# Kernel optimization log

Hardware: AMD Instinct MI355X
Metric: run time of the kernel (lower is better)

The kernel has to match this reference:

```python
"""Two-layer interleaved hybrid decoder trunk (causal).

Layer 0: macaron half-step SwiGLU -> Griffin recurrent block (RG-LRU) -> macaron half-step SwiGLU.
Layer 1: macaron half-step SwiGLU -> LongNet-style mixture of dilated sliding-window attentions
         (QK-norm, shared T5 relative-position bias, groups merged by softmax denominators) -> half-step SwiGLU.
Input  x: (BATCH, SEQ, D_MODEL) float32.  Output: (BATCH, SEQ, D_MODEL).
"""
import math
import jax, jax.numpy as jnp
from jax import lax

D_MODEL = 1024
BATCH = 8
SEQ = 2048
DEPTH = 2

N_MIXERS = 2
N_A_LAYERS = (DEPTH + 1) // 2
N_B_LAYERS = DEPTH // 2
RMS_EPS = 1e-6

D_FF = 2816
FFN_RES = 0.5

D_RNN = 1280
N_RNN_BLOCKS = 10
RNN_BLOCK = D_RNN // N_RNN_BLOCKS
CONV_WIDTH = 4
LRU_C = 8.0

HEAD_DIM = 64
HEADS_PER_GROUP = D_MODEL // HEAD_DIM
DILATION_GROUPS = ((128, 1), (512, 4), (2048, 16))
N_GROUPS = len(DILATION_GROUPS)
N_ATT_HEADS = N_GROUPS * HEADS_PER_GROUP
QKV_WIDTH = 3 * N_ATT_HEADS * HEAD_DIM
ATT_OUT_WIDTH = HEADS_PER_GROUP * HEAD_DIM
N_BUCKETS = 32
MAX_DISTANCE = 2048


def rms_norm(x, g):
    xf = x.astype(jnp.float32)
    y = xf * lax.rsqrt(jnp.mean(xf * xf, axis=-1, keepdims=True) + RMS_EPS)
    return (y * g.astype(jnp.float32)).astype(x.dtype)


def swiglu(x, w_in, w_out):
    gate, up = jnp.split(x @ w_in, 2, axis=-1)
    return (jax.nn.silu(gate) * up) @ w_out


def rglru_mixer(x, w_in, conv_w, conv_b, w_a, b_a, w_x, b_x, lam, w_out):
    B, S, _ = x.shape
    gate, u = jnp.split(x @ w_in, 2, axis=-1)
    up = jnp.pad(u, ((0, 0), (CONV_WIDTH - 1, 0), (0, 0)))
    conv = conv_b
    for k in range(CONV_WIDTH):
        conv = conv + up[:, k:k + S] * conv_w[k]
    uf = conv.astype(jnp.float32)
    ub = uf.reshape(B, S, N_RNN_BLOCKS, RNN_BLOCK)
    r = jax.nn.sigmoid(jnp.einsum('bsnc,ncd->bsnd', ub, w_a.astype(jnp.float32)).reshape(B, S, D_RNN) + b_a.astype(jnp.float32))
    i = jax.nn.sigmoid(jnp.einsum('bsnc,ncd->bsnd', ub, w_x.astype(jnp.float32)).reshape(B, S, D_RNN) + b_x.astype(jnp.float32))
    log_a = -LRU_C * r * jax.nn.softplus(-lam.astype(jnp.float32))
    a = jnp.exp(log_a)
    b = jnp.sqrt(-jnp.expm1(2.0 * log_a)) * (i * uf)

    def combine(left, right):
        a1, b1 = left
        a2, b2 = right
        return a1 * a2, a2 * b1 + b2

    _, h = lax.associative_scan(combine, (a, b), axis=1)
    y = h.astype(x.dtype) * jax.nn.gelu(gate)
    return y @ w_out


def t5_causal_bucket(dist):
    max_exact = N_BUCKETS // 2
    n = jnp.maximum(dist, 0)
    nf = jnp.maximum(n, 1).astype(jnp.float32)
    large = max_exact + (jnp.log(nf / max_exact) / math.log(MAX_DISTANCE / max_exact) * (N_BUCKETS - max_exact)).astype(jnp.int32)
    large = jnp.minimum(large, N_BUCKETS - 1)
    return jnp.where(n < max_exact, n, large)


def dilated_group(q, k, v, bias_tbl, window, dilation):
    B, S, H, Dh = q.shape
    d = dilation
    blk = window // dilation
    span = d * blk
    Sp = ((S + span - 1) // span) * span
    pad = ((0, 0), (0, Sp - S), (0, 0), (0, 0))
    L = Sp // d
    nb = L // blk

    def to_sub(t):
        t = jnp.pad(t, pad).reshape(B, L, d, H, Dh).transpose(0, 2, 1, 3, 4)
        return t.reshape(B, d, nb, blk, H, Dh)

    def with_prev(t):
        prev = jnp.pad(t, ((0, 0), (0, 0), (1, 0), (0, 0), (0, 0), (0, 0)))[:, :, :-1]
        return jnp.concatenate([prev, t], axis=3)

    qs = to_sub(q).astype(jnp.float32)
    ks = with_prev(to_sub(k)).astype(jnp.float32)
    vs = with_prev(to_sub(v))
    scores = jnp.einsum('brnqhc,brnkhc->brnhqk', qs, ks) * (HEAD_DIM ** -0.5)

    qi = jnp.arange(blk)[:, None]
    kj = jnp.arange(2 * blk)[None, :]
    dist = qi - kj + blk
    band = (dist >= 0) & (dist <= blk)
    key_exists = (jnp.arange(nb)[:, None, None] > 0) | (kj[None] >= blk)
    mask = (band[None] & key_exists)[:, None]
    bias = bias_tbl.astype(jnp.float32)[t5_causal_bucket(dist * d)].transpose(2, 0, 1)
    scores = jnp.where(mask, scores + bias, -jnp.inf)
    lse = jax.nn.logsumexp(scores, axis=-1)
    p = jnp.exp(scores - lse[..., None])
    o = jnp.einsum('brnhqk,brnkhc->brnqhc', p, vs.astype(jnp.float32))
    o = o.reshape(B, d, L, H, Dh).transpose(0, 2, 1, 3, 4).reshape(B, Sp, H, Dh)[:, :S]
    lse = lse.transpose(0, 1, 2, 4, 3).reshape(B, d, L, H).transpose(0, 2, 1, 3).reshape(B, Sp, H)[:, :S]
    return o, lse


def dilated_attention(x, w_qkv, q_gain, k_gain, rel_bias, w_o):
    B, S, _ = x.shape
    qkv = (x @ w_qkv).reshape(B, S, 3, N_GROUPS, HEADS_PER_GROUP, HEAD_DIM)
    q = rms_norm(qkv[:, :, 0], q_gain)
    k = rms_norm(qkv[:, :, 1], k_gain)
    v = qkv[:, :, 2]
    outs, lses = [], []
    for g, (window, dilation) in enumerate(DILATION_GROUPS):
        tbl = rel_bias[:, g * HEADS_PER_GROUP:(g + 1) * HEADS_PER_GROUP]
        o, lse = dilated_group(q[:, :, g], k[:, :, g], v[:, :, g], tbl, window, dilation)
        outs.append(o)
        lses.append(lse)
    wts = jax.nn.softmax(jnp.stack(lses, axis=0), axis=0)
    o = jnp.einsum('gbsh,gbshc->bshc', wts, jnp.stack(outs, axis=0))
    return o.reshape(B, S, ATT_OUT_WIDTH).astype(x.dtype) @ w_o


def setup_inputs(seed: int = 0) -> dict:
    key = jax.random.key(seed)
    ks = jax.random.split(key, 24)
    nrm = jax.random.normal
    f32 = jnp.float32
    x = nrm(ks[0], (BATCH, SEQ, D_MODEL), f32)
    norm_g = 1.0 + 0.05 * nrm(ks[1], (DEPTH, 3, D_MODEL), f32)
    ffn_w_in = nrm(ks[2], (DEPTH, 2, D_MODEL, 2 * D_FF), f32) * D_MODEL ** -0.5
    ffn_w_out = nrm(ks[3], (DEPTH, 2, D_FF, D_MODEL), f32) * D_FF ** -0.5
    rnn_w_in = nrm(ks[4], (N_A_LAYERS, D_MODEL, 2 * D_RNN), f32) * D_MODEL ** -0.5
    rnn_conv_w = nrm(ks[5], (N_A_LAYERS, CONV_WIDTH, D_RNN), f32) * CONV_WIDTH ** -0.5
    rnn_conv_b = 0.02 * nrm(ks[6], (N_A_LAYERS, D_RNN), f32)
    rnn_w_a = nrm(ks[7], (N_A_LAYERS, N_RNN_BLOCKS, RNN_BLOCK, RNN_BLOCK), f32) * RNN_BLOCK ** -0.5
    rnn_b_a = 0.02 * nrm(ks[8], (N_A_LAYERS, D_RNN), f32)
    rnn_w_x = nrm(ks[9], (N_A_LAYERS, N_RNN_BLOCKS, RNN_BLOCK, RNN_BLOCK), f32) * RNN_BLOCK ** -0.5
    rnn_b_x = 0.02 * nrm(ks[10], (N_A_LAYERS, D_RNN), f32)
    a_c = jax.random.uniform(ks[11], (N_A_LAYERS, D_RNN), f32, 0.9, 0.999)
    a_base = a_c ** (1.0 / LRU_C)
    rnn_lambda = jnp.log(a_base) - jnp.log1p(-a_base)
    rnn_w_out = nrm(ks[12], (N_A_LAYERS, D_RNN, D_MODEL), f32) * D_RNN ** -0.5
    att_w_qkv = nrm(ks[13], (N_B_LAYERS, D_MODEL, QKV_WIDTH), f32) * D_MODEL ** -0.5
    att_q_gain = 1.0 + 0.05 * nrm(ks[14], (N_B_LAYERS, HEAD_DIM), f32)
    att_k_gain = 1.0 + 0.05 * nrm(ks[15], (N_B_LAYERS, HEAD_DIM), f32)
    att_w_o = nrm(ks[16], (N_B_LAYERS, ATT_OUT_WIDTH, D_MODEL), f32) * ATT_OUT_WIDTH ** -0.5
    rel_bias = 0.5 * nrm(ks[17], (N_BUCKETS, N_ATT_HEADS), f32)
    return {'x': x, 'norm_g': norm_g, 'ffn_w_in': ffn_w_in, 'ffn_w_out': ffn_w_out,
            'rnn_w_in': rnn_w_in, 'rnn_conv_w': rnn_conv_w, 'rnn_conv_b': rnn_conv_b,
            'rnn_w_a': rnn_w_a, 'rnn_b_a': rnn_b_a, 'rnn_w_x': rnn_w_x, 'rnn_b_x': rnn_b_x,
            'rnn_lambda': rnn_lambda, 'rnn_w_out': rnn_w_out,
            'att_w_qkv': att_w_qkv, 'att_q_gain': att_q_gain, 'att_k_gain': att_k_gain,
            'att_w_o': att_w_o, 'rel_bias': rel_bias}


def reference(x, norm_g, ffn_w_in, ffn_w_out, rnn_w_in, rnn_conv_w, rnn_conv_b,
              rnn_w_a, rnn_b_a, rnn_w_x, rnn_b_x, rnn_lambda, rnn_w_out,
              att_w_qkv, att_q_gain, att_k_gain, att_w_o, rel_bias):
    for layer in range(DEPTH):
        g = norm_g[layer]
        x = x + FFN_RES * swiglu(rms_norm(x, g[0]), ffn_w_in[layer, 0], ffn_w_out[layer, 0])
        h = rms_norm(x, g[1])
        j = layer // N_MIXERS
        if layer % N_MIXERS == 0:
            x = x + rglru_mixer(h, rnn_w_in[j], rnn_conv_w[j], rnn_conv_b[j], rnn_w_a[j], rnn_b_a[j],
                                rnn_w_x[j], rnn_b_x[j], rnn_lambda[j], rnn_w_out[j])
        else:
            x = x + dilated_attention(h, att_w_qkv[j], att_q_gain[j], att_k_gain[j], rel_bias, att_w_o[j])
        x = x + FFN_RES * swiglu(rms_norm(x, g[2]), ffn_w_in[layer, 1], ffn_w_out[layer, 1])
    return x
```

## Files before the change

kernel.hip:

```cpp
#include <hip/hip_runtime.h>
#include <cstdio>
#include <cstdint>

#ifndef SINGLE_LAUNCH
#define SINGLE_LAUNCH 1
#define DUP_MASK 0u
#define DUP_N 1
#endif

namespace pg8 {
#define PG8_LAS __attribute__((address_space(3)))
typedef unsigned short bf16_t;
typedef short bf16x8 __attribute__((ext_vector_type(8)));
typedef float f32x4 __attribute__((ext_vector_type(4)));
typedef unsigned u32x4 __attribute__((ext_vector_type(4)));
constexpr int BM = 256, BK = 64, HALF = 128, HTB = HALF * BK * 2, STAGE_BYTES = 8 * HTB, NXCD = 8, WGM = 8;

__host__ __device__ __forceinline__ int lds_byte(int r, int c) { const int st = (r >> 4) * 2 + (c >> 5), rr = r & 15, cc = c & 31, ob = rr * 64 + cc * 2; return st * 1024 + (ob ^ (((ob >> 9) & 1) << 5)); }
__host__ __device__ __forceinline__ void stage_rc(int b, int& R, int& C) { const int st = b / 1024, sb = b % 1024, swz = sb ^ (((sb >> 9) & 1) << 5); R = (st >> 1) * 16 + swz / 64; C = (st & 1) * 32 + (swz % 64) / 2; }
__host__ __device__ __forceinline__ int perm32(int rho) { const int n = rho >> 4, i = rho & 15; return 8 * (i >> 2) + 4 * n + (i & 3); }

struct Unit { int pm, pn; };
struct Gemm { const bf16_t* A; const bf16_t* Bt; int M, N, K; };

struct StaticOrder {
    int nM, nN, nwg, G, c;
    __host__ __device__ void init(int M, int N, int G_, int c_) { nM = M / BM; nN = N / BM; nwg = nM * nN; G = G_; c = c_; }
    __host__ __device__ bool next(int i, Unit& u) const {
        const long L = (long)i * G + c; if (L >= nwg) return false;
        int wgid = (int)L; { const int q = nwg / NXCD, r = nwg % NXCD, xcd = wgid % NXCD, off = wgid / NXCD; wgid = (xcd < r ? xcd * (q + 1) : r * (q + 1) + (xcd - r) * q) + off; }
        const int nig = WGM * nN, gid = wgid / nig, fm = gid * WGM, gsz = (nM - fm) < WGM ? (nM - fm) : WGM;
        u.pm = fm + ((wgid % nig) % gsz); u.pn = (wgid % nig) / gsz; return true;
    }
    __device__ __forceinline__ void a_ready(const Unit&) const {}
    __device__ __forceinline__ void done(const Unit&) const {}
};

__device__ __forceinline__ unsigned cvt_pk_bf16(float lo, float hi) { unsigned r; asm volatile("v_cvt_pk_bf16_f32 %0, %1, %2" : "=v"(r) : "v"(lo), "v"(hi)); return r; }

template <class Epi, class Sched, bool ALIGN_EPI = false, bool SP2 = false>
__device__ __forceinline__ void gemm_phase(PG8_LAS unsigned char* lds, const Gemm g, const Sched& S, const Epi& E) {
    int tid_ = threadIdx.x; asm volatile("" : "+v"(tid_));
    const int tid = tid_, wid = __builtin_amdgcn_readfirstlane(tid >> 6), lane = tid & 63, wr = wid >> 2, wc = wid & 3, fr = lane & 15, fq = lane >> 4;
    const int K = g.K, nt = K / BK;
    unsigned voffA[2], voffB[2];
#pragma unroll
    for (int i = 0; i < 2; ++i) { int R, C; stage_rc(tid * 16 + i * 8192, R, C); const int Rb = Epi::PERM ? ((R & ~31) + perm32(R & 31)) : R;
        voffA[i] = (unsigned)(R * K + C) * 2u; voffB[i] = (unsigned)(Rb * K + C) * 2u; }
    const size_t kstep = (size_t)(BK * 2);
    const size_t hstep = (size_t)HALF * K * 2;
    const size_t tstep = 2 * hstep;
    const unsigned ldsw = (unsigned)wid * 1024u;
    const int aoff = lds_byte(wr * 64 + fr, fq * 8), boff = lds_byte(wc * 32 + fr, fq * 8);
#define PG8_SA(b, h) (((b) * 2 + (h)) * HTB)
#define PG8_SB(b, h) ((4 + (b) * 2 + (h)) * HTB)
#define PG8_STAGE(bufoff, gbase, voff) do { _Pragma("unroll") for (int _i = 0; _i < 2; ++_i) \
        __builtin_amdgcn_global_load_lds((const unsigned*)((const char*)(gbase) + (voff)[_i]), (PG8_LAS unsigned*)(lds + (bufoff) + ldsw + _i * 8192), 16, 0, 0); } while (0)
#define PG8_LDA(dst, b, h) do { _Pragma("unroll") for (int m = 0; m < 4; ++m) _Pragma("unroll") for (int k = 0; k < 2; ++k) dst[m][k] = *(const PG8_LAS bf16x8*)(lds + PG8_SA(b, h) + aoff + m * 2048 + k * 1024); } while (0)
#define PG8_LDB(dst, b, h) do { _Pragma("unroll") for (int n = 0; n < 2; ++n) _Pragma("unroll") for (int k = 0; k < 2; ++k) dst[n][k] = *(const PG8_LAS bf16x8*)(lds + PG8_SB(b, h) + boff + n * 2048 + k * 1024); } while (0)
#define PG8_MMA(ai, bj, At, Bt) do { __builtin_amdgcn_s_setprio(1); _Pragma("unroll") for (int m = 0; m < 4; ++m) _Pragma("unroll") for (int n = 0; n < 2; ++n) _Pragma("unroll") for (int k = 0; k < 2; ++k) \
        acc[ai][bj][m][n] = __builtin_amdgcn_mfma_f32_16x16x32_bf16(Bt[n][k], At[m][k], acc[ai][bj][m][n], 0, 0, 0); __builtin_amdgcn_s_setprio(0); } while (0)
#define PG8_WAIT_V(n) asm volatile("s_waitcnt vmcnt(" #n ")" ::: "memory")
#define PG8_WAIT_L(n) asm volatile("s_waitcnt lgkmcnt(" #n ")" ::: "memory")
#define PG8_BAR __builtin_amdgcn_s_barrier()
#define PG8_SCHED __builtin_amdgcn_sched_barrier(0)
    Unit cur, nxt; int ui = 0;
    if (!S.next(0, cur)) return;
    f32x4 acc[2][2][4][2];
#pragma unroll
    for (int a = 0; a < 2; ++a)
#pragma unroll
        for (int b = 0; b < 2; ++b)
#pragma unroll
            for (int m = 0; m < 4; ++m)
#pragma unroll
                for (int n = 0; n < 2; ++n) acc[a][b][m][n] = (f32x4){0.f, 0.f, 0.f, 0.f};
    bf16x8 At[4][2], B0[2][2], B1[2][2];
    const char* cA = (const char*)g.A + (size_t)cur.pm * tstep; const char* cB = (const char*)g.Bt + (size_t)cur.pn * tstep;
    S.a_ready(cur);
    if constexpr (SP2) {
        PG8_STAGE(PG8_SB(0, 0), cB, voffB); PG8_STAGE(PG8_SB(0, 1), cB + hstep, voffB); PG8_STAGE(PG8_SA(0, 0), cA, voffA); PG8_STAGE(PG8_SA(0, 1), cA + hstep, voffA);
        if (wr == 1) PG8_BAR;
        PG8_WAIT_V(2); PG8_BAR;
        PG8_STAGE(PG8_SB(1, 0), cB + kstep, voffB); PG8_STAGE(PG8_SA(1, 0), cA + kstep, voffA); PG8_STAGE(PG8_SB(1, 1), cB + hstep + kstep, voffB);
        PG8_WAIT_V(6); PG8_BAR;
    } else {
        PG8_STAGE(PG8_SB(0, 0), cB, voffB); PG8_STAGE(PG8_SA(0, 0), cA, voffA); PG8_STAGE(PG8_SB(0, 1), cB + hstep, voffB); PG8_STAGE(PG8_SA(0, 1), cA + hstep, voffA);
        if (wr == 1) PG8_BAR;
        PG8_WAIT_V(4); PG8_BAR;
        PG8_STAGE(PG8_SB(1, 0), cB + kstep, voffB); PG8_STAGE(PG8_SA(1, 0), cA + kstep, voffA); PG8_STAGE(PG8_SB(1, 1), cB + hstep + kstep, voffB);
        PG8_WAIT_V(6); PG8_BAR;
    }
    for (;;) {
        const bool has_next = S.next(ui + 1, nxt);
        const char* nA = has_next ? (const char*)g.A + (size_t)nxt.pm * tstep : cA; const char* nB = has_next ? (const char*)g.Bt + (size_t)nxt.pn * tstep : cB;
        for (int t = 0; t < nt; t += 2) {
            const bool last = (t == nt - 2);
            const char* a1 = cA + (size_t)(t + 1) * kstep;
            const char* a2 = last ? nA : cA + (size_t)(t + 2) * kstep; const char* b2 = last ? nB : cB + (size_t)(t + 2) * kstep;
            const char* a3 = a2 + kstep; const char* b3 = b2 + kstep;
            if (last && has_next) S.a_ready(nxt);
            if constexpr (SP2) {
            PG8_LDB(B0, 0, 0); PG8_LDB(B1, 0, 1); PG8_SCHED; PG8_LDA(At, 0, 0); PG8_STAGE(PG8_SA(1, 1), a1 + hstep, voffA);
            PG8_WAIT_V(8); PG8_WAIT_L(0); PG8_BAR; PG8_MMA(0, 0, At, B0); PG8_MMA(0, 1, At, B1); PG8_BAR; PG8_SCHED;
            PG8_LDA(At, 0, 1); PG8_STAGE(PG8_SB(0, 0), b2, voffB); PG8_STAGE(PG8_SB(0, 1), b2 + hstep, voffB); PG8_STAGE(PG8_SA(0, 0), a2, voffA);
            PG8_WAIT_V(8); PG8_WAIT_L(0); PG8_BAR; PG8_MMA(1, 0, At, B0); PG8_MMA(1, 1, At, B1); PG8_BAR; PG8_SCHED;
            PG8_LDB(B0, 1, 0); PG8_LDB(B1, 1, 1); PG8_SCHED; PG8_LDA(At, 1, 0); PG8_STAGE(PG8_SA(0, 1), a2 + hstep, voffA);
            PG8_WAIT_V(8); PG8_WAIT_L(0); PG8_BAR; PG8_MMA(0, 0, At, B0); PG8_MMA(0, 1, At, B1); PG8_BAR; PG8_SCHED;
            PG8_LDA(At, 1, 1); PG8_STAGE(PG8_SB(1, 0), b3, voffB); PG8_STAGE(PG8_SB(1, 1), b3 + hstep, voffB); PG8_STAGE(PG8_SA(1, 0), a3, voffA);
            PG8_WAIT_V(8); PG8_WAIT_L(0); PG8_BAR; PG8_MMA(1, 0, At, B0); PG8_MMA(1, 1, At, B1); PG8_BAR; PG8_SCHED;
            } else {
            PG8_LDB(B0, 0, 0); PG8_SCHED; PG8_LDA(At, 0, 0); PG8_STAGE(PG8_SA(1, 1), a1 + hstep, voffA);
            PG8_WAIT_L(8); PG8_BAR; PG8_WAIT_L(0); PG8_MMA(0, 0, At, B0); PG8_BAR; PG8_SCHED;
            PG8_LDB(B1, 0, 1); PG8_STAGE(PG8_SB(0, 0), b2, voffB);
            PG8_BAR; PG8_WAIT_L(0); PG8_MMA(0, 1, At, B1); PG8_BAR;
            PG8_LDA(At, 0, 1); PG8_STAGE(PG8_SA(0, 0), a2, voffA);
            PG8_BAR; PG8_WAIT_L(0); PG8_MMA(1, 0, At, B0); PG8_BAR; PG8_SCHED;
            PG8_STAGE(PG8_SB(0, 1), b2 + hstep, voffB);
            PG8_WAIT_V(6); PG8_BAR; PG8_MMA(1, 1, At, B1); PG8_BAR;
            PG8_LDB(B0, 1, 0); PG8_SCHED; PG8_LDA(At, 1, 0); PG8_STAGE(PG8_SA(0, 1), a2 + hstep, voffA);
            PG8_WAIT_L(8); PG8_BAR; PG8_WAIT_L(0); PG8_MMA(0, 0, At, B0); PG8_BAR; PG8_SCHED;
            PG8_LDB(B1, 1, 1); PG8_STAGE(PG8_SB(1, 0), b3, voffB);
            PG8_BAR; PG8_WAIT_L(0); PG8_MMA(0, 1, At, B1); PG8_BAR;
            PG8_LDA(At, 1, 1); PG8_STAGE(PG8_SA(1, 0), a3, voffA);
            PG8_BAR; PG8_WAIT_L(0); PG8_MMA(1, 0, At, B0); PG8_BAR; PG8_SCHED;
            PG8_STAGE(PG8_SB(1, 1), b3 + hstep, voffB);
            PG8_WAIT_V(6); PG8_BAR; PG8_MMA(1, 1, At, B1); PG8_BAR;
            }
        }
        if constexpr (ALIGN_EPI) { if (wr == 0) PG8_BAR; }
        E(acc, cur, wr, wc, fr, fq); S.done(cur);
        if (!has_next) break;
#pragma unroll
        for (int a = 0; a < 2; ++a)
#pragma unroll
            for (int b = 0; b < 2; ++b)
#pragma unroll
                for (int m = 0; m < 4; ++m)
#pragma unroll
                    for (int n = 0; n < 2; ++n) acc[a][b][m][n] = (f32x4){0.f, 0.f, 0.f, 0.f};
        cur = nxt; cA = nA; cB = nB; ++ui;
        if constexpr (ALIGN_EPI) { if (wr == 1) PG8_BAR; }
    }
    PG8_WAIT_V(0);
    if constexpr (!ALIGN_EPI) { if (wr == 0) PG8_BAR; }
    PG8_BAR;
#undef PG8_SA
#undef PG8_SB
#undef PG8_STAGE
#undef PG8_LDA
#undef PG8_LDB
#undef PG8_MMA
#undef PG8_WAIT_V
#undef PG8_WAIT_L
#undef PG8_BAR
#undef PG8_SCHED
}
}

constexpr int BATCH = 8, SEQ = 2048, D = 1024, M = BATCH * SEQ;
constexpr int FF = 2816, DRNN = 1280, NBLK = 10, RBLK = 128, CONVW = 4;
constexpr int NHEAD = 16, HD = 64, NGRP = 3, NQKV = 9216;
constexpr float RMS_EPS = 1e-6f;
constexpr float LOG2E = 1.4426950408889634f;
constexpr int NWAVES = 8;

typedef unsigned short bf16;
typedef unsigned v4u __attribute__((ext_vector_type(4)));
typedef unsigned v2u __attribute__((ext_vector_type(2)));
typedef float f32x4 __attribute__((ext_vector_type(4)));
#define GAS __attribute__((address_space(1)))
#define LAS __attribute__((address_space(3)))
typedef GAS unsigned gu32;
#define RLX_AGENT __ATOMIC_RELAXED, __HIP_MEMORY_SCOPE_AGENT
#define LDS_WAIT() asm volatile("s_waitcnt lgkmcnt(0)" ::: "memory")

constexpr size_t MiB = 1u << 20;
constexpr size_t WS_CTL = 0, CTL_ZERO_BYTES = 1 * MiB;
constexpr size_t WS_SSQ = 1 * MiB;
constexpr size_t WS_BIAS = 2 * MiB;
constexpr size_t WS_XB = 3 * MiB;
constexpr size_t WS_WO = 35 * MiB;
constexpr size_t WS_WQKV = 37 * MiB;
constexpr size_t WS_QKV = 55 * MiB;
constexpr size_t QKV_SLAB = (size_t)M * 1024 * 2;
constexpr size_t WS_LSE = 343 * MiB;
constexpr size_t WS_END = 346 * MiB;
constexpr size_t WS_WIN0 = 55 * MiB, WS_WOUT0 = 66 * MiB, WS_WIN1 = 72 * MiB, WS_WOUT1 = 83 * MiB, WS_WIN2 = 89 * MiB, WS_WOUT2 = 100 * MiB;
constexpr size_t WS_WRIN = 106 * MiB, WS_WROUT = 111 * MiB, WS_WA = 114 * MiB, WS_WX = 114 * MiB + 512 * 1024;
constexpr size_t WS_ACT = 115 * MiB;
constexpr size_t WS_G = 203 * MiB, WS_U = 243 * MiB, WS_Y = 283 * MiB;
constexpr size_t WS_ATT = WS_QKV + 3 * QKV_SLAB;
constexpr size_t WS_WIN3 = WS_QKV + 6 * QKV_SLAB, WS_WOUT3 = WS_WIN3 + 11 * MiB;
constexpr size_t WS_ACT3 = WS_QKV;
static_assert(WS_Y + (size_t)M * DRNN * 2 <= WS_LSE && WS_ACT + (size_t)M * FF * 2 <= WS_G && WS_WX + 327680 <= WS_ACT, "ws map");
static_assert(WS_QKV + 9 * QKV_SLAB == WS_LSE && WS_LSE + (size_t)3 * M * 16 * 4 <= WS_END, "ws map");
constexpr int CW_BAR = 4096;

constexpr int RING_BYTES = 131072, LDSCTL_OFF = RING_BYTES, MISC_OFF = LDSCTL_OFF + 320;
constexpr int LDS_BYTES = 147456;

#define XB_TMO      128
#define XB_XCNT(j)  (256  + 64 * (j))
#define XB_XSUB(j)  (1280 + 64 * (j))
#define XB_XGEN(j)  (2304 + 64 * (j))
#define XB_TOP      3328
#define XB_TOPGEN   3392
#define XCD_BAR_WORDS 3456
#define XB_SPIN_CAP (1u << 18)
__device__ __forceinline__ unsigned xb_ld(unsigned* p)              { return __hip_atomic_load(p, __ATOMIC_RELAXED, __HIP_MEMORY_SCOPE_AGENT); }
__device__ __forceinline__ unsigned xb_add(unsigned* p, unsigned v) { return __hip_atomic_fetch_add(p, v, __ATOMIC_RELAXED, __HIP_MEMORY_SCOPE_AGENT); }
__device__ __forceinline__ unsigned xb_xcc_id() { return (unsigned)__builtin_amdgcn_s_getreg((3 << 11) | 20) & 0xFu; }
#define XB_SPIN(cond, bar) do { unsigned _sp = 0; while (cond) { __builtin_amdgcn_s_sleep(1); \
    if ((++_sp & 255u) == 0u) { if (xb_ld(&(bar)[XB_TMO])) break; if (_sp > XB_SPIN_CAP) { atomicAdd(&(bar)[XB_TMO], 1u); break; } } } } while (0)
struct XcdBarrier { unsigned* bar; unsigned x; volatile LAS unsigned* st; };
__device__ __forceinline__ XcdBarrier xcd_barrier_post(unsigned* bar, volatile LAS unsigned* st) {
    XcdBarrier b; b.bar = bar; b.x = xb_xcc_id(); b.st = st;
    if (threadIdx.x == 0) (void)xb_add(&bar[XB_XCNT(b.x)], 1u);
    return b;
}
__device__ __forceinline__ void xcd_barrier_complete(unsigned* bar, unsigned x, unsigned& nloc, unsigned& nx) {
    const unsigned G = gridDim.x * gridDim.y * gridDim.z;
    unsigned sum, cnt, mine, sp = 0u;
    for (;;) {
        sum = 0u; cnt = 0u; mine = 0u;
#pragma unroll
        for (unsigned j = 0; j < 16; ++j) { const unsigned c = xb_ld(&bar[XB_XCNT(j)]); sum += c; cnt += (c > 0u) ? 1u : 0u; mine = (j == x) ? c : mine; }
        if (sum == G) break;
        __builtin_amdgcn_s_sleep(1);
        if ((++sp & 255u) == 0u) { if (xb_ld(&bar[XB_TMO])) break; if (sp > XB_SPIN_CAP) { atomicAdd(&bar[XB_TMO], 1u); break; } }
    }
    nloc = mine > 0u ? mine : 1u; nx = cnt > 0u ? cnt : 1u;
}
__device__ __forceinline__ void xcd_barrier(const XcdBarrier& b) {
    asm volatile("s_waitcnt vmcnt(0)" ::: "memory");
    __syncthreads();
    if (threadIdx.x == 0) {
        unsigned* bar = b.bar;
        __builtin_amdgcn_s_waitcnt(0);
        unsigned nloc = b.st[0], nx = b.st[1];
        if (nloc == 0u) { xcd_barrier_complete(bar, b.x, nloc, nx); b.st[0] = nloc; b.st[1] = nx; }
        const unsigned old = xb_add(&bar[XB_XSUB(b.x)], 1u);
        const unsigned gen = old / nloc;
        if (old + 1u == (gen + 1u) * nloc) {
            __builtin_amdgcn_fence(__ATOMIC_RELEASE, "agent");
            asm volatile("s_waitcnt vmcnt(0)" ::: "memory");
            const unsigned og = xb_add(&bar[XB_TOP], 1u);
            const unsigned tg = og / nx;
            if (og + 1u == (tg + 1u) * nx) xb_add(&bar[XB_TOPGEN], 1u);
            else XB_SPIN(xb_ld(&bar[XB_TOPGEN]) == tg, bar);
            __builtin_amdgcn_fence(__ATOMIC_ACQUIRE, "agent");
            xb_add(&bar[XB_XGEN(b.x)], 1u);
            asm volatile("s_waitcnt vmcnt(0)" ::: "memory");
        } else {
            XB_SPIN(xb_ld(&bar[XB_XGEN(b.x)]) == gen, bar);
            __builtin_amdgcn_fence(__ATOMIC_ACQUIRE, "agent");
            asm volatile("s_waitcnt vmcnt(0)" ::: "memory");
        }
    }
    __syncthreads();
}

__device__ __forceinline__ unsigned f2bf(float f) { unsigned u = __builtin_bit_cast(unsigned, f); return (u + 0x7fffu + ((u >> 16) & 1u)) >> 16; }
__device__ __forceinline__ unsigned pk2(float lo, float hi) { return f2bf(lo) | (f2bf(hi) << 16); }
__device__ __forceinline__ float bf_lo(unsigned w) { return __builtin_bit_cast(float, w << 16); }
__device__ __forceinline__ float bf_hi(unsigned w) { return __builtin_bit_cast(float, w & 0xffff0000u); }
__device__ __forceinline__ float bf2f(bf16 v) { return __builtin_bit_cast(float, (unsigned)v << 16); }
__device__ __forceinline__ float wave_sum(float v) {
#pragma unroll
    for (int o = 1; o < 64; o <<= 1) v += __shfl_xor(v, o);
    return v;
}
__device__ __forceinline__ float fast_sigmoid(float x) { return __builtin_amdgcn_rcpf(1.f + __builtin_amdgcn_exp2f(-LOG2E * x)); }
__device__ __forceinline__ float row_rstd(const float* ssq, int row) {
    const f32x4* p = (const f32x4*)(ssq + (size_t)row * 16); const f32x4 a = p[0], b = p[1], c = p[2], d = p[3];
    const float s = ((a.x + a.y) + (a.z + a.w)) + ((b.x + b.y) + (b.z + b.w)) + ((c.x + c.y) + (c.z + c.w)) + ((d.x + d.y) + (d.z + d.w));
    return rsqrtf(s * (1.0f / D) + RMS_EPS);
}

__device__ __forceinline__ void rows_rstd(const float* ssq, int row0  , int fq, float (&rs)[2][4]) {
    f32x4 part[2][4];
#pragma unroll
    for (int ai = 0; ai < 2; ++ai)
#pragma unroll
        for (int m = 0; m < 4; ++m) part[ai][m] = *(const f32x4*)(ssq + (size_t)(row0 + ai * 128 + m * 16) * 16 + 4 * fq);
#pragma unroll
    for (int ai = 0; ai < 2; ++ai)
#pragma unroll
        for (int m = 0; m < 4; ++m) { float t = (part[ai][m][0] + part[ai][m][1]) + (part[ai][m][2] + part[ai][m][3]); t += __shfl_xor(t, 16); t += __shfl_xor(t, 32);
            rs[ai][m] = rsqrtf(t * (1.0f / D) + RMS_EPS); }
}
using pg8::Unit;
struct EpiSwiGLU {
    static constexpr bool PERM = true;
    const float* ssq; bf16* act;
    __device__ __forceinline__ void operator()(const f32x4 (&acc)[2][2][4][2], const Unit& u, int wr, int wc, int fr, int fq) const {
        float rsv[2][4]; rows_rstd(ssq, u.pm * 256 + wr * 64 + fr, fq, rsv);
#pragma unroll
        for (int ai = 0; ai < 2; ++ai)
#pragma unroll
            for (int m = 0; m < 4; ++m) {
                const int row = u.pm * 256 + ai * 128 + wr * 64 + m * 16 + fr;
                const float rs = rsv[ai][m];
                float v[8];
#pragma unroll
                for (int n = 0; n < 2; ++n)
#pragma unroll
                    for (int e = 0; e < 4; ++e) { const float g = acc[ai][0][m][n][e] * rs, up = acc[ai][1][m][n][e] * rs; v[n * 4 + e] = g * fast_sigmoid(g) * up; }
                v4u w; w.x = pg8::cvt_pk_bf16(v[0], v[1]); w.y = pg8::cvt_pk_bf16(v[2], v[3]); w.z = pg8::cvt_pk_bf16(v[4], v[5]); w.w = pg8::cvt_pk_bf16(v[6], v[7]);
                *(v4u*)(act + (size_t)row * FF + u.pn * 128 + wc * 32 + 8 * fq) = w;
            }
    }
};
struct EpiRes {
    static constexpr bool PERM = true;
    const float* xin; float* xout; bf16* xb; float* ssq; float scale;
    __device__ __forceinline__ void operator()(const f32x4 (&acc)[2][2][4][2], const Unit& u, int wr, int wc, int fr, int fq) const {
#pragma unroll
        for (int ai = 0; ai < 2; ++ai) {
            f32x4 xv[4][2][2];
#pragma unroll
            for (int m = 0; m < 4; ++m)
#pragma unroll
                for (int bj = 0; bj < 2; ++bj) { const size_t off = (size_t)(u.pm * 256 + ai * 128 + wr * 64 + m * 16 + fr) * D + u.pn * 256 + bj * 128 + wc * 32 + 8 * fq;
                    xv[m][bj][0] = *(const f32x4*)(xin + off); xv[m][bj][1] = *(const f32x4*)(xin + off + 4); }
#pragma unroll
            for (int m = 0; m < 4; ++m) {
                const int row = u.pm * 256 + ai * 128 + wr * 64 + m * 16 + fr;
                float ss = 0.f;
#pragma unroll
                for (int bj = 0; bj < 2; ++bj) {
                    const size_t off = (size_t)row * D + u.pn * 256 + bj * 128 + wc * 32 + 8 * fq;
                    const f32x4 y0 = xv[m][bj][0] + acc[ai][bj][m][0] * scale, y1 = xv[m][bj][1] + acc[ai][bj][m][1] * scale;
                    *(f32x4*)(xout + off) = y0; *(f32x4*)(xout + off + 4) = y1;
                    v4u w; w.x = pg8::cvt_pk_bf16(y0[0], y0[1]); w.y = pg8::cvt_pk_bf16(y0[2], y0[3]); w.z = pg8::cvt_pk_bf16(y1[0], y1[1]); w.w = pg8::cvt_pk_bf16(y1[2], y1[3]);
                    *(v4u*)(xb + off) = w;
                    ss += (y0[0] * y0[0] + y0[1] * y0[1]) + (y0[2] * y0[2] + y0[3] * y0[3]) + (y1[0] * y1[0] + y1[1] * y1[1]) + (y1[2] * y1[2] + y1[3] * y1[3]);
                }
                ss += __shfl_xor(ss, 16); ss += __shfl_xor(ss, 32);
                if (fq == 0) ssq[(size_t)row * 16 + u.pn * 4 + wc] = ss;
            }
            asm volatile("" ::: "memory");
        }
    }
};
struct EpiRnnIn {
    static constexpr bool PERM = true;
    const float* ssq; bf16* Gb; bf16* Ub;
    __device__ __forceinline__ void operator()(const f32x4 (&acc)[2][2][4][2], const Unit& u, int wr, int wc, int fr, int fq) const {
        const bool is_gate = u.pn < 5; bf16* dstb = is_gate ? Gb : Ub; const int pc = is_gate ? u.pn : u.pn - 5;
        float rsv[2][4]; rows_rstd(ssq, u.pm * 256 + wr * 64 + fr, fq, rsv);
#pragma unroll
        for (int ai = 0; ai < 2; ++ai)
#pragma unroll
            for (int m = 0; m < 4; ++m) {
                const int row = u.pm * 256 + ai * 128 + wr * 64 + m * 16 + fr;
                const float rs = rsv[ai][m];
#pragma unroll
                for (int bj = 0; bj < 2; ++bj) {
                    float v[8];
#pragma unroll
                    for (int n = 0; n < 2; ++n)
#pragma unroll
                        for (int e = 0; e < 4; ++e) { float x = acc[ai][bj][m][n][e] * rs;
                            if (is_gate) { const float z = 1.5957691216057308f * (x + 0.044715f * x * x * x); x = x * fast_sigmoid(z); }
                            v[n * 4 + e] = x; }
                    v4u w; w.x = pg8::cvt_pk_bf16(v[0], v[1]); w.y = pg8::cvt_pk_bf16(v[2], v[3]); w.z = pg8::cvt_pk_bf16(v[4], v[5]); w.w = pg8::cvt_pk_bf16(v[6], v[7]);
                    *(v4u*)(dstb + (size_t)row * DRNN + pc * 256 + bj * 128 + wc * 32 + 8 * fq) = w;
                }
            }
    }
};
struct EpiQKV {
    static constexpr bool PERM = true;
    const float* ssq; const float* qgain; const float* kgain; bf16* qkv;
    __device__ __forceinline__ void operator()(const f32x4 (&acc)[2][2][4][2], const Unit& u, int wr, int wc, int fr, int fq) const {
        const int hs = u.pn * 4 + wc, kind = hs / 48, gh = hs - kind * 48, g = gh >> 4, h = gh & 15, l2d = 2 * g;
        const float* gain = (kind == 0) ? qgain : kgain; const float gsc = (kind == 0) ? 0.125f * LOG2E : 1.f;
        bf16* slab = qkv + (size_t)(kind * 3 + g) * ((size_t)M * 1024);
        float rsv[2][4]; rows_rstd(ssq, u.pm * 256 + wr * 64 + fr, fq, rsv);
        f32x4 gv[2][2];
#pragma unroll
        for (int bj = 0; bj < 2; ++bj)
#pragma unroll
            for (int n = 0; n < 2; ++n) { gv[bj][n] = (f32x4){1.f, 1.f, 1.f, 1.f}; if (kind < 2) gv[bj][n] = *(const f32x4*)(gain + 32 * bj + 8 * fq + 4 * n) * gsc; }
#pragma unroll
        for (int ai = 0; ai < 2; ++ai)
#pragma unroll
            for (int m = 0; m < 4; ++m) {
                const int row = u.pm * 256 + ai * 128 + wr * 64 + m * 16 + fr;
                const float rs = rsv[ai][m];
                f32x4 v[2][2]; float ss = 0.f;
#pragma unroll
                for (int bj = 0; bj < 2; ++bj)
#pragma unroll
                    for (int n = 0; n < 2; ++n) { v[bj][n] = acc[ai][bj][m][n] * rs; const f32x4 t = v[bj][n]; ss += (t[0] * t[0] + t[1] * t[1]) + (t[2] * t[2] + t[3] * t[3]); }
                ss += __shfl_xor(ss, 16); ss += __shfl_xor(ss, 32);
                const float rn = (kind < 2) ? rsqrtf(ss * (1.0f / HD) + RMS_EPS) : 1.f;
                const int b = row >> 11, t = row & 2047, rres = t & ((1 << l2d) - 1), l = t >> l2d, L = 2048 >> l2d;
                bf16* dst = slab + ((size_t)(b * 16 + h) * 2048 + rres * L + l) * 64 + 8 * fq;
#pragma unroll
                for (int bj = 0; bj < 2; ++bj) {
                    const f32x4 a0 = v[bj][0] * gv[bj][0] * rn, a1 = v[bj][1] * gv[bj][1] * rn;
                    v4u w; w.x = pg8::cvt_pk_bf16(a0[0], a0[1]); w.y = pg8::cvt_pk_bf16(a0[2], a0[3]); w.z = pg8::cvt_pk_bf16(a1[0], a1[1]); w.w = pg8::cvt_pk_bf16(a1[2], a1[3]);
                    *(v4u*)(dst + 32 * bj) = w;
                }
            }
    }
};

struct Args { const float* in[18]; float* out; unsigned char* ws; int ph_lo, ph_hi; };
enum { I_X = 0, I_NORMG, I_FFN_WIN, I_FFN_WOUT, I_RNN_WIN, I_CONV_W, I_CONV_B, I_WA, I_BA, I_WX, I_BX, I_LAM, I_RNN_WOUT, I_WQKV, I_QGAIN, I_KGAIN, I_WO, I_RELB };

struct Ctx { LAS unsigned char* lds; int tid, lane, wave, G, vcu; unsigned char* ws; };

typedef short v4i16_t __attribute__((ext_vector_type(4)));
__device__ __forceinline__ v4i16_t vtr16(const LAS unsigned char* p) { return __builtin_amdgcn_ds_read_tr16_b64_v4i16((LAS v4i16_t*)p); }
enum { CM_NONE = 0, CM_FFN = 1, CM_QKV = 2 };
__device__ __forceinline__ int colmap(int mode, int vr) {
    if (mode == CM_FFN) { const int pn = vr >> 8, w = vr & 255; return (w >> 7) * FF + 128 * pn + (w & 127); }
    if (mode == CM_QKV) { const int pn = vr >> 8, w = vr & 255, bj = w >> 7, wc = (w >> 5) & 3, j = w & 31; return 256 * pn + 64 * wc + 32 * bj + j; }
    return vr;
}
__device__ __forceinline__ void transpose_item(const float* W, int K, int N, const float* gvec, bf16* WT, int mode, LAS unsigned char* scr, int item, int lane) {
    const int nblk = N / 64, kb = item / nblk, nb = item - kb * nblk, k0 = 64 * kb, vr0 = 64 * nb;
    const int col4 = lane & 15, rsub = lane >> 4, nsrc = colmap(mode, vr0 + 32 * (col4 >> 3)) + (col4 & 7) * 4;
    const float* src = W + (size_t)(k0 + rsub) * N + nsrc;
    f32x4 w[16];
#pragma unroll
    for (int i = 0; i < 16; ++i) w[i] = *(const GAS f32x4*)(src + (size_t)(4 * i) * N);
    if (gvec) {
#pragma unroll
        for (int i = 0; i < 16; ++i) w[i] = w[i] * gvec[k0 + 4 * i + rsub];
    }
#pragma unroll
    for (int i = 0; i < 16; ++i) { v2u p; p.x = pg8::cvt_pk_bf16(w[i][0], w[i][1]); p.y = pg8::cvt_pk_bf16(w[i][2], w[i][3]);
        *(LAS v2u*)(scr + (col4 >> 3) * 4096 + (4 * i + rsub) * 64 + (col4 & 7) * 8) = p; }
    const int q = (lane & 15) >> 2, p4 = lane & 3, gidx = lane >> 4;
#pragma unroll
    for (int r = 0; r < 8; ++r) { const int nb16 = r >> 1, kh = r & 1, kbase = 32 * kh + 8 * gidx;
        const LAS unsigned char* a = scr + (nb16 >> 1) * 4096 + (kbase + q) * 64 + ((nb16 & 1) * 16 + 4 * p4) * 2;
        const v4i16_t lo = vtr16(a), hi = vtr16(a + 4 * 64);
        v4u o; { const v2u l2 = __builtin_bit_cast(v2u, lo), h2 = __builtin_bit_cast(v2u, hi); o.x = l2.x; o.y = l2.y; o.z = h2.x; o.w = h2.y; }
        *(GAS v4u*)(WT + (size_t)(vr0 + nb16 * 16 + (lane & 15)) * K + k0 + kbase) = o; }
}
struct MatJob { const float* W; int K, N; const float* g; bf16* WT; int mode; };
__device__ __forceinline__ MatJob mat_job(const Ctx& C, const Args& a, int idx) {
    unsigned char* ws = C.ws; const float* ng = a.in[I_NORMG]; MatJob j;
    switch (idx) {
    case 0: j = MatJob{a.in[I_FFN_WIN] + (size_t)0 * D * 2 * FF, D, 2 * FF, ng + 0 * D, (bf16*)(ws + WS_WIN0), CM_FFN}; break;
    case 1: j = MatJob{a.in[I_FFN_WOUT] + (size_t)0 * FF * D, FF, D, nullptr, (bf16*)(ws + WS_WOUT0), CM_NONE}; break;
    case 2: j = MatJob{a.in[I_RNN_WIN], D, 2 * DRNN, ng + 1 * D, (bf16*)(ws + WS_WRIN), CM_NONE}; break;
    case 3: j = MatJob{a.in[I_RNN_WOUT], DRNN, D, nullptr, (bf16*)(ws + WS_WROUT), CM_NONE}; break;
    case 4: j = MatJob{a.in[I_FFN_WIN] + (size_t)1 * D * 2 * FF, D, 2 * FF, ng + 2 * D, (bf16*)(ws + WS_WIN1), CM_FFN}; break;
    case 5: j = MatJob{a.in[I_FFN_WOUT] + (size_t)1 * FF * D, FF, D, nullptr, (bf16*)(ws + WS_WOUT1), CM_NONE}; break;
    case 6: j = MatJob{a.in[I_FFN_WIN] + (size_t)2 * D * 2 * FF, D, 2 * FF, ng + 3 * D, (bf16*)(ws + WS_WIN2), CM_FFN}; break;
    case 7: j = MatJob{a.in[I_FFN_WOUT] + (size_t)2 * FF * D, FF, D, nullptr, (bf16*)(ws + WS_WOUT2), CM_NONE}; break;
    case 8: j = MatJob{a.in[I_WQKV], D, NQKV, ng + 4 * D, (bf16*)(ws + WS_WQKV), CM_QKV}; break;
    case 9: j = MatJob{a.in[I_WO], D, D, nullptr, (bf16*)(ws + WS_WO), CM_NONE}; break;
    case 10: j = MatJob{a.in[I_FFN_WIN] + (size_t)3 * D * 2 * FF, D, 2 * FF, ng + 5 * D, (bf16*)(ws + WS_WIN3), CM_FFN}; break;
    default: j = MatJob{a.in[I_FFN_WOUT] + (size_t)3 * FF * D, FF, D, nullptr, (bf16*)(ws + WS_WOUT3), CM_NONE}; break;
    }
    return j;
}
__device__ __forceinline__ void convert_mats(const Ctx& C, const Args& a, int first, int last) {
    LAS unsigned char* scr = C.lds + C.wave * 8192;
    const int gw = C.vcu * NWAVES + C.wave, NGW = C.G * NWAVES;
    int base = 0;
    for (int mi = first; mi < last; ++mi) {
        const MatJob j = mat_job(C, a, mi); const int cnt = (j.K / 64) * (j.N / 64);
        int it = (gw - base) % NGW; if (it < 0) it += NGW;
        for (; it < cnt; it += NGW) transpose_item(j.W, j.K, j.N, j.g, j.WT, j.mode, scr, it, C.lane);
        base += cnt;
    }
}
__device__ __forceinline__ int t5_bucket(int n) {
    if (n < 16) return n;
    int b = 16;
    b += (n >= 22) + (n >= 30) + (n >= 40) + (n >= 54) + (n >= 73) + (n >= 99) + (n >= 134) + (n >= 182) + (n >= 246) + (n >= 332) + (n >= 450) + (n >= 609) + (n >= 825) + (n >= 1117) + (n >= 1513);
    return b;
}
__device__ __forceinline__ void p_prologue(const Ctx& C, const Args& a) {
    convert_mats(C, a, 0, 10);
    const int gw = C.vcu * NWAVES + C.wave, NGW = C.G * NWAVES;
    {   LAS unsigned char* scr = C.lds + C.wave * 8192;
        for (int it = gw; it < 2 * NBLK * 4; it += NGW) { const int which = it / (NBLK * 4), r = it % (NBLK * 4), blk = r >> 2, sub = r & 3;
            const float* W = (which ? a.in[I_WX] : a.in[I_WA]) + (size_t)blk * RBLK * RBLK; bf16* WT = (bf16*)(C.ws + (which ? WS_WX : WS_WA)) + (size_t)blk * RBLK * RBLK;
            transpose_item(W, RBLK, RBLK, nullptr, WT, CM_NONE, scr, sub, C.lane); } }
    const float* x = a.in[I_X]; bf16* xb = (bf16*)(C.ws + WS_XB); float* ssq = (float*)(C.ws + WS_SSQ);
    for (int m = gw; m < M; m += NGW) {
        const GAS f32x4* xr = (const GAS f32x4*)(x + (size_t)m * D) + C.lane; f32x4 v[4]; float s = 0.f;
#pragma unroll
        for (int j = 0; j < 4; ++j) { v[j] = xr[64 * j]; s += (v[j].x * v[j].x + v[j].y * v[j].y) + (v[j].z * v[j].z + v[j].w * v[j].w); }
        s = wave_sum(s);
        GAS v2u* o8 = (GAS v2u*)(xb + (size_t)m * D) + C.lane;
#pragma unroll
        for (int j = 0; j < 4; ++j) { v2u w; w.x = pk2(v[j].x, v[j].y); w.y = pk2(v[j].z, v[j].w); o8[64 * j] = w; }
        if (C.lane < 16) ssq[(size_t)m * 16 + C.lane] = (C.lane == 0) ? s : 0.f;
    }
    float* bt = (float*)(C.ws + WS_BIAS); const float* rb = a.in[I_RELB];
    for (int i = blockIdx.x * 512 + C.tid; i < 48 * 129; i += C.G * 512) { const int gh = i / 129, dist = i - gh * 129, g = gh >> 4;
        bt[gh * 132 + dist] = rb[t5_bucket(dist << (2 * g)) * 48 + gh] * LOG2E; }
}

typedef float f32x16 __attribute__((ext_vector_type(16)));
typedef short bf16x8v __attribute__((ext_vector_type(8)));
constexpr int RM_WB = 0, RM_WB_GATE = 64 * 272, RM_UF = 36864, RM_UF_ROW = 272, RM_CW = RM_UF + 256 * RM_UF_ROW, RM_CMP = RM_CW + 2560, RM_END = RM_CMP + 2 * 2 * 8 * 64 * 4;
static_assert(RM_WB + 2 * RM_WB_GATE <= RM_UF && RM_END <= RING_BYTES, "rnn-mid LDS map");
__device__ __forceinline__ bf16x8v pack8(const float (&v)[8]) {
    v4u w; w.x = pg8::cvt_pk_bf16(v[0], v[1]); w.y = pg8::cvt_pk_bf16(v[2], v[3]); w.z = pg8::cvt_pk_bf16(v[4], v[5]); w.w = pg8::cvt_pk_bf16(v[6], v[7]);
    return __builtin_bit_cast(bf16x8v, w);
}
__device__ __forceinline__ void p_rnn_mid(const Ctx& C, const Args& a) {
    const bf16* U = (const bf16*)(C.ws + WS_U); const bf16* Gb = (const bf16*)(C.ws + WS_G); bf16* Y = (bf16*)(C.ws + WS_Y);
    const bf16* WAb = (const bf16*)(C.ws + WS_WA); const bf16* WXb = (const bf16*)(C.ws + WS_WX);
    LAS unsigned char* L = C.lds;
    LAS float* CW = (LAS float*)(L + RM_CW); LAS float* CMP = (LAS float*)(L + RM_CMP);
    const int lane = C.lane, r32 = lane & 31, hh = lane >> 5, wave = C.wave, tid = C.tid;
    for (int item = blockIdx.x; item < BATCH * NBLK * 2; item += C.G) {
        const int b = item / (NBLK * 2), n = (item % (NBLK * 2)) >> 1, half = item & 1;
        __syncthreads();
#pragma unroll
        for (int p = 0; p < 4; ++p) { const int idx = p * 512 + tid, gate = idx >> 10, rem = idx & 1023, row = rem >> 4, c16 = rem & 15;
            const v4u w = *(const v4u*)((gate ? WXb : WAb) + (size_t)(n * 128 + 64 * half + row) * 128 + c16 * 8);
            *(LAS v4u*)(L + RM_WB + gate * RM_WB_GATE + row * 272 + c16 * 16) = w; }
        CW[tid] = a.in[I_CONV_W][(tid >> 7) * DRNN + n * 128 + (tid & 127)];
        if (tid < 128) CW[512 + tid] = a.in[I_CONV_B][n * 128 + tid];
        __syncthreads();
        float ba[2], bx[2], spl[2], Ht[2];
#pragma unroll
        for (int cb = 0; cb < 2; ++cb) { const int ch = n * 128 + 64 * half + 32 * cb + r32; ba[cb] = a.in[I_BA][ch]; bx[cb] = a.in[I_BX][ch];
            spl[cb] = -8.0f * LOG2E * log1pf(expf(-a.in[I_LAM][ch])); Ht[cb] = 0.f; }
        for (int tile = 0; tile < 8; ++tile) {
            const int tposw = tile * 256 + wave * 32;
            const size_t tok0 = (size_t)b * SEQ + tposw;
            bf16x8v af[8];
#pragma unroll
            for (int s = 0; s < 8; ++s) {
                const int c0 = 16 * s + 8 * hh; const bf16* up = U + (tok0 + r32) * DRNN + n * 128 + c0; const int tp = tposw + r32;
                v4u uu[4];
#pragma unroll
                for (int k = 0; k < 4; ++k) { uu[k] = (v4u){0u, 0u, 0u, 0u}; if (tp - (3 - k) >= 0) uu[k] = *(const v4u*)(up - (size_t)(3 - k) * DRNN); }
                float v[8];
                { const f32x4 b0 = *(const LAS f32x4*)(CW + 512 + c0), b1 = *(const LAS f32x4*)(CW + 512 + c0 + 4);
                  v[0] = b0[0]; v[1] = b0[1]; v[2] = b0[2]; v[3] = b0[3]; v[4] = b1[0]; v[5] = b1[1]; v[6] = b1[2]; v[7] = b1[3]; }
#pragma unroll
                for (int k = 0; k < 4; ++k) { const f32x4 w0 = *(const LAS f32x4*)(CW + k * 128 + c0), w1 = *(const LAS f32x4*)(CW + k * 128 + c0 + 4);
                    v[0] += w0[0] * bf_lo(uu[k].x); v[1] += w0[1] * bf_hi(uu[k].x); v[2] += w0[2] * bf_lo(uu[k].y); v[3] += w0[3] * bf_hi(uu[k].y);
                    v[4] += w1[0] * bf_lo(uu[k].z); v[5] += w1[1] * bf_hi(uu[k].z); v[6] += w1[2] * bf_lo(uu[k].w); v[7] += w1[3] * bf_hi(uu[k].w); }
                af[s] = pack8(v);
                if ((s >> 2) == half) { LAS float* d = (LAS float*)(L + RM_UF + (wave * 32 + r32) * RM_UF_ROW) + (c0 - 64 * half);
                    *(LAS f32x4*)d = (f32x4){v[0], v[1], v[2], v[3]}; *(LAS f32x4*)(d + 4) = (f32x4){v[4], v[5], v[6], v[7]}; }
            }
            f32x16 acc[2][2];
#pragma unroll
            for (int gt = 0; gt < 2; ++gt)
#pragma unroll
                for (int cb = 0; cb < 2; ++cb)
#pragma unroll
                    for (int e = 0; e < 16; ++e) acc[gt][cb][e] = 0.f;
#pragma unroll
            for (int s = 0; s < 8; ++s)
#pragma unroll
                for (int gt = 0; gt < 2; ++gt)
#pragma unroll
                    for (int cb = 0; cb < 2; ++cb) {
                        const bf16x8v bfr = *(const LAS bf16x8v*)(L + RM_WB + gt * RM_WB_GATE + (32 * cb + r32) * 272 + (16 * s + 8 * hh) * 2);
                        acc[gt][cb] = __builtin_amdgcn_mfma_f32_32x32x16_bf16(af[s], bfr, acc[gt][cb], 0, 0, 0);
                    }
            float gv[2][16];
#pragma unroll
            for (int cb = 0; cb < 2; ++cb)
#pragma unroll
                for (int e = 0; e < 16; ++e) {
                    const int tl = (e & 3) + 8 * (e >> 2) + 4 * hh;
                    const float uf = *((const LAS float*)(L + RM_UF + (wave * 32 + tl) * RM_UF_ROW) + 32 * cb + r32);
                    const float r = fast_sigmoid(acc[0][cb][e] + ba[cb]), ii = fast_sigmoid(acc[1][cb][e] + bx[cb]);
                    const float av = __builtin_amdgcn_exp2f(r * spl[cb]);
                    const float bv = __builtin_amdgcn_sqrtf(fmaxf(1.f - av * av, 0.f)) * (ii * uf);
                    acc[0][cb][e] = av; acc[1][cb][e] = bv;
                    gv[cb][e] = bf2f(Gb[(tok0 + tl) * DRNN + n * 128 + 64 * half + 32 * cb + r32]);
                }
            float A0[2][4], B0[2][4], A1[2][4], B1[2][4];
            const int par = tile & 1;
#pragma unroll
            for (int cb = 0; cb < 2; ++cb) {
                float Aw = 1.f, Bw = 0.f;
#pragma unroll
                for (int q = 0; q < 4; ++q) {
                    const float a0 = acc[0][cb][4 * q], a1 = acc[0][cb][4 * q + 1], a2 = acc[0][cb][4 * q + 2], a3 = acc[0][cb][4 * q + 3];
                    const float Ag = (a0 * a1) * (a2 * a3);
                    const float Bg = ((acc[1][cb][4 * q] * a1 + acc[1][cb][4 * q + 1]) * a2 + acc[1][cb][4 * q + 2]) * a3 + acc[1][cb][4 * q + 3];
                    const float pA = __shfl_xor(Ag, 32), pB = __shfl_xor(Bg, 32);
                    A0[cb][q] = hh ? pA : Ag; B0[cb][q] = hh ? pB : Bg; A1[cb][q] = hh ? Ag : pA; B1[cb][q] = hh ? Bg : pB;
                    Bw = Bw * A0[cb][q] + B0[cb][q]; Aw *= A0[cb][q]; Bw = Bw * A1[cb][q] + B1[cb][q]; Aw *= A1[cb][q];
                }
                if (hh == 0) { CMP[((par * 2 + 0) * 8 + wave) * 64 + 32 * cb + r32] = Aw; CMP[((par * 2 + 1) * 8 + wave) * 64 + 32 * cb + r32] = Bw; }
            }
            __syncthreads();
#pragma unroll
            for (int cb = 0; cb < 2; ++cb) {
                float h = Ht[cb], hin = 0.f;
#pragma unroll
                for (int v = 0; v < 8; ++v) { const float Av = CMP[((par * 2 + 0) * 8 + v) * 64 + 32 * cb + r32], Bv = CMP[((par * 2 + 1) * 8 + v) * 64 + 32 * cb + r32];
                    hin = (v == wave) ? h : hin; h = Av * h + Bv; }
                Ht[cb] = h;
                float hc = hin;
#pragma unroll
                for (int q = 0; q < 4; ++q) {
                    const float c0 = hc; hc = A0[cb][q] * hc + B0[cb][q]; const float c1 = hc; hc = A1[cb][q] * hc + B1[cb][q];
                    float hv = hh ? c1 : c0;
#pragma unroll
                    for (int i = 0; i < 4; ++i) { const int e = 4 * q + i; hv = acc[0][cb][e] * hv + acc[1][cb][e];
                        const int tl = (e & 3) + 8 * (e >> 2) + 4 * hh;
                        Y[(tok0 + tl) * DRNN + n * 128 + 64 * half + 32 * cb + r32] = (bf16)f2bf(hv * gv[cb][e]); }
                }
            }
        }
    }
}
constexpr int AT_EXT = 0, AT_VT = 1024;
__device__ __forceinline__ void p_attn(const Ctx& C, const bool dry) {
    bf16* QKV = (bf16*)(C.ws + WS_QKV); float* LSE = (float*)(C.ws + WS_LSE); const float* bt = (const float*)(C.ws + WS_BIAS);
    const size_t SLAB = (size_t)M * 1024;
    LAS float* ext = (LAS float*)(C.lds + AT_EXT);
    LAS unsigned char* vt = C.lds + AT_VT + C.wave * 4096;
    const int lane = C.lane, r32 = lane & 31, hh = lane >> 5, wave = C.wave, tid = C.tid;
    const int vtr_off = (4 * hh + ((lane & 15) >> 2)) * 64 + ((lane >> 4) & 1) * 32 + (lane & 3) * 8;
    for (int it = blockIdx.x; it < NGRP * BATCH * NHEAD * 8; it += C.G) {
        const int g = it >> 10, rem = it & 1023, bh = rem >> 3, chunk = (rem + (it >> 8)) & 7, l2d = 2 * g, L = SEQ >> l2d;
        const int llin0 = chunk * 256 + wave * 32, l0 = llin0 & (L - 1);
        bf16* qbase = QKV + (size_t)g * SLAB + ((size_t)bh * SEQ + llin0) * HD;
        const bf16* kres = qbase + 3 * SLAB - (size_t)l0 * HD; const bf16* vres = qbase + 6 * SLAB - (size_t)l0 * HD;
        __syncthreads();
        if (tid < 192) { const int dist = tid - 32; ext[tid] = (dist >= 0 && dist <= 128) ? bt[(g * 16 + (bh & 15)) * 132 + dist] : -1e30f; }
        __syncthreads();
        bf16x8v qf[4];
#pragma unroll
        for (int s = 0; s < 4; ++s) qf[s] = *(const bf16x8v*)(qbase + r32 * HD + 16 * s + 8 * hh);
        f32x16 o0, o1;
#pragma unroll
        for (int e = 0; e < 16; ++e) { o0[e] = 0.f; o1[e] = 0.f; }
        float mrow = -1e30f, lsum = 0.f;
        const int kb_lo = (l0 - 128) > 0 ? (l0 - 128) : 0;
        for (int kb = l0; kb >= kb_lo; kb -= 32) {
            const bf16* kblk = kres + (size_t)kb * HD; const bf16* vblk = vres + (size_t)kb * HD;
            v4u vv[4];
#pragma unroll
            for (int i = 0; i < 4; ++i) vv[i] = *(const v4u*)(vblk + (lane >> 1) * HD + (lane & 1) * 32 + 8 * i);
            bf16x8v kf[4];
#pragma unroll
            for (int s = 0; s < 4; ++s) kf[s] = *(const bf16x8v*)(kblk + r32 * HD + 16 * s + 8 * hh);
#pragma unroll
            for (int i = 0; i < 4; ++i) *(LAS v4u*)(vt + (lane & 1) * 2048 + (lane >> 1) * 64 + 16 * i) = vv[i];
            f32x16 p;
#pragma unroll
            for (int e = 0; e < 16; ++e) p[e] = 0.f;
#pragma unroll
            for (int s = 0; s < 4; ++s) p = __builtin_amdgcn_mfma_f32_32x32x16_bf16(kf[s], qf[s], p, 0, 0, 0);
            const int eb = l0 + r32 - kb - 4 * hh + 32;
            float bm = -1e30f;
#pragma unroll
            for (int e = 0; e < 16; ++e) { p[e] += ext[eb - ((e & 3) + 8 * (e >> 2))]; bm = fmaxf(bm, p[e]); }
            bm = fmaxf(bm, __shfl_xor(bm, 32));
            const float mn = fmaxf(mrow, bm), alpha = __builtin_amdgcn_exp2f(mrow - mn); mrow = mn;
            float ps = 0.f;
#pragma unroll
            for (int e = 0; e < 16; ++e) { p[e] = __builtin_amdgcn_exp2f(p[e] - mn); ps += p[e]; }
            lsum = lsum * alpha + ps;
#pragma unroll
            for (int e = 0; e < 16; ++e) { o0[e] *= alpha; o1[e] *= alpha; }
            bf16x8v pf[2];
#pragma unroll
            for (int s = 0; s < 2; ++s) { const float t8[8] = {p[8 * s], p[8 * s + 1], p[8 * s + 2], p[8 * s + 3], p[8 * s + 4], p[8 * s + 5], p[8 * s + 6], p[8 * s + 7]}; pf[s] = pack8(t8); }
#pragma unroll
            for (int s = 0; s < 2; ++s) {
                const v4i16_t a00 = vtr16(vt + 0 * 2048 + (16 * s) * 64 + vtr_off), a01 = vtr16(vt + 0 * 2048 + (16 * s + 8) * 64 + vtr_off);
                const v4i16_t a10 = vtr16(vt + 1 * 2048 + (16 * s) * 64 + vtr_off), a11 = vtr16(vt + 1 * 2048 + (16 * s + 8) * 64 + vtr_off);
                const bf16x8v va0 = (bf16x8v){a00[0], a00[1], a00[2], a00[3], a01[0], a01[1], a01[2], a01[3]};
                const bf16x8v va1 = (bf16x8v){a10[0], a10[1], a10[2], a10[3], a11[0], a11[1], a11[2], a11[3]};
                o0 = __builtin_amdgcn_mfma_f32_32x32x16_bf16(va0, pf[s], o0, 0, 0, 0);
                o1 = __builtin_amdgcn_mfma_f32_32x32x16_bf16(va1, pf[s], o1, 0, 0, 0);
            }
        }
        const float ltot = lsum + __shfl_xor(lsum, 32), inv = 1.f / ltot;
        bf16* orow = qbase + r32 * HD;
        if (!dry)
#pragma unroll
        for (int q = 0; q < 4; ++q) {
            v2u w0, w1;
            w0.x = pg8::cvt_pk_bf16(o0[4 * q] * inv, o0[4 * q + 1] * inv); w0.y = pg8::cvt_pk_bf16(o0[4 * q + 2] * inv, o0[4 * q + 3] * inv);
            w1.x = pg8::cvt_pk_bf16(o1[4 * q] * inv, o1[4 * q + 1] * inv); w1.y = pg8::cvt_pk_bf16(o1[4 * q + 2] * inv, o1[4 * q + 3] * inv);
            *(v2u*)(orow + 8 * q + 4 * hh) = w0; *(v2u*)(orow + 32 + 8 * q + 4 * hh) = w1;
        }
        if (hh == 0) { const int llin = llin0 + r32, rres = llin >> (11 - l2d), l = llin & (L - 1), t = (l << l2d) + rres, row = (bh >> 4) * SEQ + t;
            LSE[((size_t)g * M + row) * 16 + (bh & 15)] = mrow + log2f(ltot); }
    }
}
__device__ __forceinline__ void p_merge(const Ctx& C, const Args& a) {
    const bf16* QKV = (const bf16*)(C.ws + WS_QKV); const float* LSE = (const float*)(C.ws + WS_LSE); bf16* ATT = (bf16*)(C.ws + WS_ATT);
    for (int idx = blockIdx.x * 512 + C.tid; idx < M * 16 * 8; idx += C.G * 512) {
        const int ch = idx & 7, h = (idx >> 3) & 15, row = idx >> 7, b = row >> 11, t = row & 2047;
        float ls[3], mxl = -INFINITY;
#pragma unroll
        for (int g = 0; g < 3; ++g) { ls[g] = LSE[((size_t)g * M + row) * 16 + h]; mxl = fmaxf(mxl, ls[g]); }
        float acc[8], wsum = 0.f;
#pragma unroll
        for (int e = 0; e < 8; ++e) acc[e] = 0.f;
#pragma unroll
        for (int g = 0; g < 3; ++g) { const float w = exp2f(ls[g] - mxl); wsum += w; const int l2d = 2 * g, rres = t & ((1 << l2d) - 1), l = t >> l2d, L = SEQ >> l2d;
            const v4u v = *(const v4u*)(QKV + (size_t)g * ((size_t)M * 1024) + ((size_t)(b * 16 + h) * SEQ + rres * L + l) * HD + 8 * ch);
            acc[0] += w * bf_lo(v.x); acc[1] += w * bf_hi(v.x); acc[2] += w * bf_lo(v.y); acc[3] += w * bf_hi(v.y); acc[4] += w * bf_lo(v.z); acc[5] += w * bf_hi(v.z); acc[6] += w * bf_lo(v.w); acc[7] += w * bf_hi(v.w); }
        const float inv = 1.f / wsum; v4u o; o.x = pk2(acc[0] * inv, acc[1] * inv); o.y = pk2(acc[2] * inv, acc[3] * inv); o.z = pk2(acc[4] * inv, acc[5] * inv); o.w = pk2(acc[6] * inv, acc[7] * inv);
        *(v4u*)(ATT + (size_t)row * 1024 + h * 64 + 8 * ch) = o;
    }
    convert_mats(C, a, 10, 12);
}

enum { PH_PROLOGUE = 0, PH_FFN_IN_0, PH_FFN_OUT_0, PH_RNN_IN, PH_RNN_MID, PH_RNN_OUT, PH_FFN_IN_1, PH_FFN_OUT_1,
       PH_FFN_IN_2, PH_FFN_OUT_2, PH_QKV, PH_ATTN, PH_MERGE, PH_WO, PH_FFN_IN_3, PH_FFN_OUT_3, NPHASE };

__global__ void __launch_bounds__(NWAVES * 64, 2) fwd_kernel(Args args) {
    extern __shared__ __attribute__((aligned(16))) unsigned char lds_raw[];
    Ctx C; C.lds = (LAS unsigned char*)lds_raw; C.tid = threadIdx.x; C.lane = C.tid & 63; C.wave = __builtin_amdgcn_readfirstlane(C.tid >> 6);
    C.G = gridDim.x; { const int bx = blockIdx.x; C.vcu = (C.G % 8 == 0) ? (bx % 8) * (C.G / 8) + bx / 8 : bx; }
    C.ws = args.ws;
    volatile LAS unsigned* MISC = (volatile LAS unsigned*)(C.lds + MISC_OFF);
    for (int u = C.tid; u < (LDS_BYTES - LDSCTL_OFF) / 4; u += NWAVES * 64) ((LAS unsigned*)(C.lds + LDSCTL_OFF))[u] = 0u;
    __syncthreads();
    unsigned* ctl = (unsigned*)args.ws;
    XcdBarrier bar; bar.bar = ctl + CW_BAR; bar.x = 0; bar.st = nullptr;
    const bool multi = (args.ph_hi - args.ph_lo) > 1;
    if (multi) bar = xcd_barrier_post(ctl + CW_BAR, MISC + 8);
    unsigned char* ws = args.ws;
    float* ssq = (float*)(ws + WS_SSQ); bf16* xb = (bf16*)(ws + WS_XB);
    for (int ph = args.ph_lo; ph < args.ph_hi; ++ph) {
        for (int rep = ((DUP_MASK >> ph) & 1u) ? DUP_N : 0; rep >= 0; --rep) {
        const bool dry = rep > 0;
        { int t_ = threadIdx.x; asm volatile("" : "+v"(t_)); C.tid = t_; C.lane = t_ & 63; }
        switch (ph) {
        case PH_PROLOGUE: p_prologue(C, args); break;
        case PH_FFN_IN_0: case PH_FFN_IN_1: case PH_FFN_IN_2: case PH_FFN_IN_3: {
            const bf16* Bt = (const bf16*)(ws + (ph == PH_FFN_IN_0 ? WS_WIN0 : ph == PH_FFN_IN_1 ? WS_WIN1 : ph == PH_FFN_IN_2 ? WS_WIN2 : WS_WIN3));
            bf16* act = (bf16*)(ws + (ph == PH_FFN_IN_3 ? WS_ACT3 : WS_ACT));
            pg8::Gemm g{xb, Bt, M, 2 * FF, D}; pg8::StaticOrder S; S.init(M, 2 * FF, C.G, (int)blockIdx.x);
            EpiSwiGLU E{ssq, act};
            pg8::gemm_phase<EpiSwiGLU, pg8::StaticOrder, true, true>(C.lds, g, S, E);
        } break;
        case PH_FFN_OUT_0: case PH_FFN_OUT_1: case PH_FFN_OUT_2: case PH_FFN_OUT_3: case PH_RNN_OUT: case PH_WO: {
            const bf16* A; const bf16* Bt; int K; float scale = 0.5f; const float* xin = args.out;
            if (ph == PH_FFN_OUT_0) { A = (const bf16*)(ws + WS_ACT); Bt = (const bf16*)(ws + WS_WOUT0); K = FF; xin = args.in[I_X]; }
            else if (ph == PH_FFN_OUT_1) { A = (const bf16*)(ws + WS_ACT); Bt = (const bf16*)(ws + WS_WOUT1); K = FF; }
            else if (ph == PH_FFN_OUT_2) { A = (const bf16*)(ws + WS_ACT); Bt = (const bf16*)(ws + WS_WOUT2); K = FF; }
            else if (ph == PH_FFN_OUT_3) { A = (const bf16*)(ws + WS_ACT3); Bt = (const bf16*)(ws + WS_WOUT3); K = FF; }
            else if (ph == PH_RNN_OUT) { A = (const bf16*)(ws + WS_Y); Bt = (const bf16*)(ws + WS_WROUT); K = DRNN; scale = 1.f; }
            else { A = (const bf16*)(ws + WS_ATT); Bt = (const bf16*)(ws + WS_WO); K = D; scale = 1.f; }
            if (dry && ph != PH_FFN_OUT_0) scale = 0.f;
            pg8::Gemm g{A, Bt, M, D, K}; pg8::StaticOrder S; S.init(M, D, C.G, (int)blockIdx.x);
            EpiRes E{xin, args.out, xb, ssq, scale};
            pg8::gemm_phase<EpiRes, pg8::StaticOrder, false, true>(C.lds, g, S, E);
        } break;
        case PH_RNN_IN: {
            pg8::Gemm g{xb, (const bf16*)(ws + WS_WRIN), M, 2 * DRNN, D}; pg8::StaticOrder S; S.init(M, 2 * DRNN, C.G, (int)blockIdx.x);
            EpiRnnIn E{ssq, (bf16*)(ws + WS_G), (bf16*)(ws + WS_U)};
            pg8::gemm_phase<EpiRnnIn, pg8::StaticOrder, true, true>(C.lds, g, S, E);
        } break;
        case PH_RNN_MID: p_rnn_mid(C, args); break;
        case PH_QKV: {
            pg8::Gemm g{xb, (const bf16*)(ws + WS_WQKV), M, NQKV, D}; pg8::StaticOrder S; S.init(M, NQKV, C.G, (int)blockIdx.x);
            EpiQKV E{ssq, args.in[I_QGAIN], args.in[I_KGAIN], (bf16*)(ws + WS_QKV)};
            pg8::gemm_phase<EpiQKV, pg8::StaticOrder, true, true>(C.lds, g, S, E);
        } break;
        case PH_ATTN: p_attn(C, dry); break;
        case PH_MERGE: p_merge(C, args); break;
        default: break;
        }
        if (dry || ph + 1 < args.ph_hi) xcd_barrier(bar);
        }
    }
}

extern "C" void kernel_launch(void* const* d_in, const int* in_sizes, int n_in, void* d_out, int out_size, void* d_ws, size_t ws_size, hipStream_t stream) {
    static int grid = 0;
    if (grid == 0) {
        if (n_in != 18 || in_sizes[0] != M * D || out_size != M * D || ws_size < WS_END) { fprintf(stderr, "kernel_launch: unexpected shapes (n_in %d, in0 %d, out %d, ws %zu)\n", n_in, n_in > 0 ? in_sizes[0] : -1, out_size, ws_size); grid = -1; return; }
        int dev = 0, cus = 0, per_cu = 0;
        if (hipGetDevice(&dev) != hipSuccess || hipDeviceGetAttribute(&cus, hipDeviceAttributeMultiprocessorCount, dev) != hipSuccess) { fprintf(stderr, "kernel_launch: device query failed\n"); grid = -1; return; }
        if (hipFuncSetAttribute((const void*)fwd_kernel, hipFuncAttributeMaxDynamicSharedMemorySize, LDS_BYTES) != hipSuccess) { fprintf(stderr, "kernel_launch: hipFuncSetAttribute failed\n"); grid = -1; return; }
        if (hipOccupancyMaxActiveBlocksPerMultiprocessor(&per_cu, (const void*)fwd_kernel, NWAVES * 64, LDS_BYTES) != hipSuccess || per_cu < 1) { fprintf(stderr, "kernel_launch: occupancy query says %d blocks per CU\n", per_cu); (void)hipGetLastError(); grid = -1; return; }
        grid = cus;
    }
    if (grid < 0) return;
    if (hipMemsetAsync(d_ws, 0, CTL_ZERO_BYTES, stream) != hipSuccess) { fprintf(stderr, "kernel_launch: memset failed\n"); return; }
    Args a{};
    for (int i = 0; i < 18; ++i) a.in[i] = (const float*)d_in[i];
    a.out = (float*)d_out; a.ws = (unsigned char*)d_ws;
#if SINGLE_LAUNCH
    a.ph_lo = 0; a.ph_hi = NPHASE;
    hipLaunchKernelGGL(fwd_kernel, dim3(grid), dim3(NWAVES * 64), LDS_BYTES, stream, a);
#else
    for (int ph = 0; ph < NPHASE; ++ph) { a.ph_lo = ph; a.ph_hi = ph + 1; hipLaunchKernelGGL(fwd_kernel, dim3(grid), dim3(NWAVES * 64), LDS_BYTES, stream, a); }
#endif
}
```

Baseline: 1.973 ms.

## Precompute row rstd in LDS, software-pipeline attention loads, vectorize epilogues

GEMM epilogues now read per-row RMS scales from an LDS table filled once per phase, replacing repeated global partial-sum reads and shuffles. Q/K gains are also staged in LDS. The attention phase prefetches the next K/V block and the next work unit's Q/K/V into registers. It loads tiles row-coalesced, reshapes them through swizzled LDS, and writes output via LDS for coalesced stores. The bias table is preloaded for all heads once. RNN conv inputs are hoisted into one batch of loads, and the SwiGLU/GELU epilogues use packed two-wide math. These changes add register and LDS pressure and assume the per-block unit count fits the table size.

```diff
diff --git a/kernel.hip b/kernel.hip
--- a/kernel.hip
+++ b/kernel.hip
@@ -6,6 +6,7 @@
 #define SINGLE_LAUNCH 1
 #define DUP_MASK 0u
 #define DUP_N 1
+#define DUP_SKIP_EPI 0
 #endif
 
 namespace pg8 {
@@ -129,7 +130,7 @@
             }
         }
         if constexpr (ALIGN_EPI) { if (wr == 0) PG8_BAR; }
-        E(acc, cur, wr, wc, fr, fq); S.done(cur);
+        E(acc, cur, ui, wr, wc, fr, fq); S.done(cur);
         if (!has_next) break;
 #pragma unroll
         for (int a = 0; a < 2; ++a)
@@ -198,7 +199,9 @@
 constexpr int CW_BAR = 4096;
 
 constexpr int RING_BYTES = 131072, LDSCTL_OFF = RING_BYTES, MISC_OFF = LDSCTL_OFF + 320;
+constexpr int RSTD_OFF = RING_BYTES + 1024, RSTD_MAX_UNITS = 9, GAIN_OFF = RSTD_OFF + RSTD_MAX_UNITS * 256 * 4;
 constexpr int LDS_BYTES = 147456;
+static_assert(GAIN_OFF + 512 <= LDS_BYTES, "LDS map");
 
 #define XB_TMO      128
 #define XB_XCNT(j)  (256  + 64 * (j))
@@ -278,36 +281,37 @@
     return rsqrtf(s * (1.0f / D) + RMS_EPS);
 }
 
-__device__ __forceinline__ void rows_rstd(const float* ssq, int row0  , int fq, float (&rs)[2][4]) {
-    f32x4 part[2][4];
-#pragma unroll
-    for (int ai = 0; ai < 2; ++ai)
-#pragma unroll
-        for (int m = 0; m < 4; ++m) part[ai][m] = *(const f32x4*)(ssq + (size_t)(row0 + ai * 128 + m * 16) * 16 + 4 * fq);
-#pragma unroll
-    for (int ai = 0; ai < 2; ++ai)
-#pragma unroll
-        for (int m = 0; m < 4; ++m) { float t = (part[ai][m][0] + part[ai][m][1]) + (part[ai][m][2] + part[ai][m][3]); t += __shfl_xor(t, 16); t += __shfl_xor(t, 32);
-            rs[ai][m] = rsqrtf(t * (1.0f / D) + RMS_EPS); }
+typedef float f32x2 __attribute__((ext_vector_type(2)));
+template <class Sched> __device__ __forceinline__ void fill_rstd(LAS unsigned char* lds, const Sched& S, const float* ssq, int tid) {
+    LAS float* rt = (LAS float*)(lds + RSTD_OFF); pg8::Unit u;
+    for (int i = 0; i < RSTD_MAX_UNITS && S.next(i, u); ++i)
+        if ((tid >> 8) == (i & 1)) { const int r = tid & 255; rt[i * 256 + r] = row_rstd(ssq, u.pm * 256 + r); }
+    __syncthreads();
 }
 using pg8::Unit;
+__device__ __forceinline__ f32x2 silu_mul_pk(f32x2 g, f32x2 up) {
+    const f32x2 t = g * (-LOG2E); f32x2 e; e.x = __builtin_amdgcn_exp2f(t.x); e.y = __builtin_amdgcn_exp2f(t.y);
+    const f32x2 d = e + 1.0f; f32x2 r; r.x = __builtin_amdgcn_rcpf(d.x); r.y = __builtin_amdgcn_rcpf(d.y);
+    return (g * r) * up;
+}
 struct EpiSwiGLU {
     static constexpr bool PERM = true;
-    const float* ssq; bf16* act;
-    __device__ __forceinline__ void operator()(const f32x4 (&acc)[2][2][4][2], const Unit& u, int wr, int wc, int fr, int fq) const {
-        float rsv[2][4]; rows_rstd(ssq, u.pm * 256 + wr * 64 + fr, fq, rsv);
+    const LAS float* rtab; bf16* act; bool skip;
+    __device__ __forceinline__ void operator()(const f32x4 (&acc)[2][2][4][2], const Unit& u, int ui, int wr, int wc, int fr, int fq) const {
+        if (skip) return;
 #pragma unroll
         for (int ai = 0; ai < 2; ++ai)
 #pragma unroll
             for (int m = 0; m < 4; ++m) {
-                const int row = u.pm * 256 + ai * 128 + wr * 64 + m * 16 + fr;
-                const float rs = rsv[ai][m];
-                float v[8];
+                const int rl = ai * 128 + wr * 64 + m * 16 + fr, row = u.pm * 256 + rl;
+                const float rs = rtab[ui * 256 + rl];
+                f32x2 v[4];
 #pragma unroll
                 for (int n = 0; n < 2; ++n)
 #pragma unroll
-                    for (int e = 0; e < 4; ++e) { const float g = acc[ai][0][m][n][e] * rs, up = acc[ai][1][m][n][e] * rs; v[n * 4 + e] = g * fast_sigmoid(g) * up; }
-                v4u w; w.x = pg8::cvt_pk_bf16(v[0], v[1]); w.y = pg8::cvt_pk_bf16(v[2], v[3]); w.z = pg8::cvt_pk_bf16(v[4], v[5]); w.w = pg8::cvt_pk_bf16(v[6], v[7]);
+                    for (int e = 0; e < 2; ++e) { const f32x2 g = (f32x2){acc[ai][0][m][n][2 * e], acc[ai][0][m][n][2 * e + 1]} * rs, up = (f32x2){acc[ai][1][m][n][2 * e], acc[ai][1][m][n][2 * e + 1]} * rs;
+                        v[n * 2 + e] = silu_mul_pk(g, up); }
+                v4u w; w.x = pg8::cvt_pk_bf16(v[0].x, v[0].y); w.y = pg8::cvt_pk_bf16(v[1].x, v[1].y); w.z = pg8::cvt_pk_bf16(v[2].x, v[2].y); w.w = pg8::cvt_pk_bf16(v[3].x, v[3].y);
                 *(v4u*)(act + (size_t)row * FF + u.pn * 128 + wc * 32 + 8 * fq) = w;
             }
     }
@@ -315,7 +319,7 @@
 struct EpiRes {
     static constexpr bool PERM = true;
     const float* xin; float* xout; bf16* xb; float* ssq; float scale;
-    __device__ __forceinline__ void operator()(const f32x4 (&acc)[2][2][4][2], const Unit& u, int wr, int wc, int fr, int fq) const {
+    __device__ __forceinline__ void operator()(const f32x4 (&acc)[2][2][4][2], const Unit& u, int ui, int wr, int wc, int fr, int fq) const {
 #pragma unroll
         for (int ai = 0; ai < 2; ++ai) {
             f32x4 xv[4][2][2];
@@ -346,26 +350,27 @@
 };
 struct EpiRnnIn {
     static constexpr bool PERM = true;
-    const float* ssq; bf16* Gb; bf16* Ub;
-    __device__ __forceinline__ void operator()(const f32x4 (&acc)[2][2][4][2], const Unit& u, int wr, int wc, int fr, int fq) const {
+    const LAS float* rtab; bf16* Gb; bf16* Ub;
+    __device__ __forceinline__ void operator()(const f32x4 (&acc)[2][2][4][2], const Unit& u, int ui, int wr, int wc, int fr, int fq) const {
         const bool is_gate = u.pn < 5; bf16* dstb = is_gate ? Gb : Ub; const int pc = is_gate ? u.pn : u.pn - 5;
-        float rsv[2][4]; rows_rstd(ssq, u.pm * 256 + wr * 64 + fr, fq, rsv);
 #pragma unroll
         for (int ai = 0; ai < 2; ++ai)
 #pragma unroll
             for (int m = 0; m < 4; ++m) {
-                const int row = u.pm * 256 + ai * 128 + wr * 64 + m * 16 + fr;
-                const float rs = rsv[ai][m];
+                const int rl = ai * 128 + wr * 64 + m * 16 + fr, row = u.pm * 256 + rl;
+                const float rs = rtab[ui * 256 + rl];
 #pragma unroll
                 for (int bj = 0; bj < 2; ++bj) {
-                    float v[8];
+                    f32x2 v[4];
 #pragma unroll
                     for (int n = 0; n < 2; ++n)
 #pragma unroll
-                        for (int e = 0; e < 4; ++e) { float x = acc[ai][bj][m][n][e] * rs;
-                            if (is_gate) { const float z = 1.5957691216057308f * (x + 0.044715f * x * x * x); x = x * fast_sigmoid(z); }
-                            v[n * 4 + e] = x; }
-                    v4u w; w.x = pg8::cvt_pk_bf16(v[0], v[1]); w.y = pg8::cvt_pk_bf16(v[2], v[3]); w.z = pg8::cvt_pk_bf16(v[4], v[5]); w.w = pg8::cvt_pk_bf16(v[6], v[7]);
+                        for (int e = 0; e < 2; ++e) { f32x2 x = (f32x2){acc[ai][bj][m][n][2 * e], acc[ai][bj][m][n][2 * e + 1]} * rs;
+                            if (is_gate) {
+                                const f32x2 t = (x * x * 0.044715f + 1.0f) * x * (-1.5957691216057308f * LOG2E); f32x2 ex; ex.x = __builtin_amdgcn_exp2f(t.x); ex.y = __builtin_amdgcn_exp2f(t.y);
+                                const f32x2 d = ex + 1.0f; f32x2 r; r.x = __builtin_amdgcn_rcpf(d.x); r.y = __builtin_amdgcn_rcpf(d.y); x = x * r; }
+                            v[n * 2 + e] = x; }
+                    v4u w; w.x = pg8::cvt_pk_bf16(v[0].x, v[0].y); w.y = pg8::cvt_pk_bf16(v[1].x, v[1].y); w.z = pg8::cvt_pk_bf16(v[2].x, v[2].y); w.w = pg8::cvt_pk_bf16(v[3].x, v[3].y);
                     *(v4u*)(dstb + (size_t)row * DRNN + pc * 256 + bj * 128 + wc * 32 + 8 * fq) = w;
                 }
             }
@@ -373,30 +378,29 @@
 };
 struct EpiQKV {
     static constexpr bool PERM = true;
-    const float* ssq; const float* qgain; const float* kgain; bf16* qkv;
-    __device__ __forceinline__ void operator()(const f32x4 (&acc)[2][2][4][2], const Unit& u, int wr, int wc, int fr, int fq) const {
+    const LAS float* rtab; const LAS float* gtab; bf16* qkv; bool skip;
+    __device__ __forceinline__ void operator()(const f32x4 (&acc)[2][2][4][2], const Unit& u, int ui, int wr, int wc, int fr, int fq) const {
+        if (skip) return;
         const int hs = u.pn * 4 + wc, kind = hs / 48, gh = hs - kind * 48, g = gh >> 4, h = gh & 15, l2d = 2 * g;
-        const float* gain = (kind == 0) ? qgain : kgain; const float gsc = (kind == 0) ? 0.125f * LOG2E : 1.f;
         bf16* slab = qkv + (size_t)(kind * 3 + g) * ((size_t)M * 1024);
-        float rsv[2][4]; rows_rstd(ssq, u.pm * 256 + wr * 64 + fr, fq, rsv);
         f32x4 gv[2][2];
 #pragma unroll
         for (int bj = 0; bj < 2; ++bj)
 #pragma unroll
-            for (int n = 0; n < 2; ++n) { gv[bj][n] = (f32x4){1.f, 1.f, 1.f, 1.f}; if (kind < 2) gv[bj][n] = *(const f32x4*)(gain + 32 * bj + 8 * fq + 4 * n) * gsc; }
+            for (int n = 0; n < 2; ++n) { gv[bj][n] = (f32x4){1.f, 1.f, 1.f, 1.f}; if (kind < 2) gv[bj][n] = *(const LAS f32x4*)(gtab + kind * 64 + 32 * bj + 8 * fq + 4 * n); }
 #pragma unroll
         for (int ai = 0; ai < 2; ++ai)
 #pragma unroll
             for (int m = 0; m < 4; ++m) {
-                const int row = u.pm * 256 + ai * 128 + wr * 64 + m * 16 + fr;
-                const float rs = rsv[ai][m];
+                const int rl = ai * 128 + wr * 64 + m * 16 + fr, row = u.pm * 256 + rl;
+                const float rs = rtab[ui * 256 + rl];
                 f32x4 v[2][2]; float ss = 0.f;
 #pragma unroll
                 for (int bj = 0; bj < 2; ++bj)
 #pragma unroll
-                    for (int n = 0; n < 2; ++n) { v[bj][n] = acc[ai][bj][m][n] * rs; const f32x4 t = v[bj][n]; ss += (t[0] * t[0] + t[1] * t[1]) + (t[2] * t[2] + t[3] * t[3]); }
-                ss += __shfl_xor(ss, 16); ss += __shfl_xor(ss, 32);
-                const float rn = (kind < 2) ? rsqrtf(ss * (1.0f / HD) + RMS_EPS) : 1.f;
+                    for (int n = 0; n < 2; ++n) { v[bj][n] = acc[ai][bj][m][n] * rs; const f32x4 t = v[bj][n] * v[bj][n]; ss += (t[0] + t[1]) + (t[2] + t[3]); }
+                float rn = 1.f;
+                if (kind < 2) { ss += __shfl_xor(ss, 16); ss += __shfl_xor(ss, 32); rn = rsqrtf(ss * (1.0f / HD) + RMS_EPS); }
                 const int b = row >> 11, t = row & 2047, rres = t & ((1 << l2d) - 1), l = t >> l2d, L = 2048 >> l2d;
                 bf16* dst = slab + ((size_t)(b * 16 + h) * 2048 + rres * L + l) * 64 + 8 * fq;
 #pragma unroll
@@ -516,9 +520,11 @@
     const bf16* WAb = (const bf16*)(C.ws + WS_WA); const bf16* WXb = (const bf16*)(C.ws + WS_WX);
     LAS unsigned char* L = C.lds;
     LAS float* CW = (LAS float*)(L + RM_CW); LAS float* CMP = (LAS float*)(L + RM_CMP);
-    const int lane = C.lane, r32 = lane & 31, hh = lane >> 5, wave = C.wave, tid = C.tid;
+    const int wave = C.wave;
     for (int item = blockIdx.x; item < BATCH * NBLK * 2; item += C.G) {
         const int b = item / (NBLK * 2), n = (item % (NBLK * 2)) >> 1, half = item & 1;
+        int tid = C.tid; asm volatile("" : "+v"(tid));
+        const int lane = tid & 63, r32 = lane & 31, hh = lane >> 5;
         __syncthreads();
 #pragma unroll
         for (int p = 0; p < 4; ++p) { const int idx = p * 512 + tid, gate = idx >> 10, rem = idx & 1023, row = rem >> 4, c16 = rem & 15;
@@ -535,19 +541,30 @@
             const int tposw = tile * 256 + wave * 32;
             const size_t tok0 = (size_t)b * SEQ + tposw;
             bf16x8v af[8];
+            v4u uu[8][4];
+            {   const int tp = tposw + r32;
+#pragma unroll
+                for (int s = 0; s < 8; ++s)
+#pragma unroll
+                    for (int k = 0; k < 4; ++k) { const int back = (tp - (3 - k) >= 0) ? (3 - k) : 0;
+                        uu[s][k] = *(const v4u*)(U + (tok0 + r32 - back) * DRNN + n * 128 + 16 * s + 8 * hh); }
+                if (tp < 3) {
+#pragma unroll
+                    for (int s = 0; s < 8; ++s)
+#pragma unroll
+                        for (int k = 0; k < 3; ++k) if (tp - (3 - k) < 0) uu[s][k] = (v4u){0u, 0u, 0u, 0u};
+                }
+            }
 #pragma unroll
             for (int s = 0; s < 8; ++s) {
-                const int c0 = 16 * s + 8 * hh; const bf16* up = U + (tok0 + r32) * DRNN + n * 128 + c0; const int tp = tposw + r32;
-                v4u uu[4];
-#pragma unroll
-                for (int k = 0; k < 4; ++k) { uu[k] = (v4u){0u, 0u, 0u, 0u}; if (tp - (3 - k) >= 0) uu[k] = *(const v4u*)(up - (size_t)(3 - k) * DRNN); }
+                const int c0 = 16 * s + 8 * hh;
                 float v[8];
                 { const f32x4 b0 = *(const LAS f32x4*)(CW + 512 + c0), b1 = *(const LAS f32x4*)(CW + 512 + c0 + 4);
                   v[0] = b0[0]; v[1] = b0[1]; v[2] = b0[2]; v[3] = b0[3]; v[4] = b1[0]; v[5] = b1[1]; v[6] = b1[2]; v[7] = b1[3]; }
 #pragma unroll
                 for (int k = 0; k < 4; ++k) { const f32x4 w0 = *(const LAS f32x4*)(CW + k * 128 + c0), w1 = *(const LAS f32x4*)(CW + k * 128 + c0 + 4);
-                    v[0] += w0[0] * bf_lo(uu[k].x); v[1] += w0[1] * bf_hi(uu[k].x); v[2] += w0[2] * bf_lo(uu[k].y); v[3] += w0[3] * bf_hi(uu[k].y);
-                    v[4] += w1[0] * bf_lo(uu[k].z); v[5] += w1[1] * bf_hi(uu[k].z); v[6] += w1[2] * bf_lo(uu[k].w); v[7] += w1[3] * bf_hi(uu[k].w); }
+                    v[0] += w0[0] * bf_lo(uu[s][k].x); v[1] += w0[1] * bf_hi(uu[s][k].x); v[2] += w0[2] * bf_lo(uu[s][k].y); v[3] += w0[3] * bf_hi(uu[s][k].y);
+                    v[4] += w1[0] * bf_lo(uu[s][k].z); v[5] += w1[1] * bf_hi(uu[s][k].z); v[6] += w1[2] * bf_lo(uu[s][k].w); v[7] += w1[3] * bf_hi(uu[s][k].w); }
                 af[s] = pack8(v);
                 if ((s >> 2) == half) { LAS float* d = (LAS float*)(L + RM_UF + (wave * 32 + r32) * RM_UF_ROW) + (c0 - 64 * half);
                     *(LAS f32x4*)d = (f32x4){v[0], v[1], v[2], v[3]}; *(LAS f32x4*)(d + 4) = (f32x4){v[4], v[5], v[6], v[7]}; }
@@ -619,46 +636,59 @@
         }
     }
 }
-constexpr int AT_EXT = 0, AT_VT = 1024;
+constexpr int AT_EXT = 0, AT_VT = 48 * 192 * 4;
+struct AttnUnit { bf16* qbase; const bf16* kres; const bf16* vres; int l0, kb_lo, eoff, g, bh, llin0; };
+__device__ __forceinline__ AttnUnit attn_unit(bf16* QKV, int it, int wave) {
+    AttnUnit u; const size_t SLAB = (size_t)M * 1024;
+    const int g = it >> 10, rem = it & 1023, bh = rem >> 3, chunk = (rem + (it >> 8)) & 7, l2d = 2 * g, L = SEQ >> l2d;
+    u.g = g; u.bh = bh; u.llin0 = chunk * 256 + wave * 32; u.l0 = u.llin0 & (L - 1); u.kb_lo = (u.l0 - 128) > 0 ? (u.l0 - 128) : 0; u.eoff = (g * 16 + (bh & 15)) * 192;
+    u.qbase = QKV + (size_t)g * SLAB + ((size_t)bh * SEQ + u.llin0) * HD;
+    u.kres = u.qbase + 3 * SLAB - (size_t)u.l0 * HD; u.vres = u.qbase + 6 * SLAB - (size_t)u.l0 * HD;
+    return u;
+}
 __device__ __forceinline__ void p_attn(const Ctx& C, const bool dry) {
     bf16* QKV = (bf16*)(C.ws + WS_QKV); float* LSE = (float*)(C.ws + WS_LSE); const float* bt = (const float*)(C.ws + WS_BIAS);
-    const size_t SLAB = (size_t)M * 1024;
     LAS float* ext = (LAS float*)(C.lds + AT_EXT);
-    LAS unsigned char* vt = C.lds + AT_VT + C.wave * 4096;
+    LAS unsigned char* vt = C.lds + AT_VT + C.wave * 8192; LAS unsigned char* kt = vt + 4096;
     const int lane = C.lane, r32 = lane & 31, hh = lane >> 5, wave = C.wave, tid = C.tid;
+    const int crow8 = lane >> 3, cch = lane & 7;
     const int vtr_off = (4 * hh + ((lane & 15) >> 2)) * 64 + ((lane >> 4) & 1) * 32 + (lane & 3) * 8;
-    for (int it = blockIdx.x; it < NGRP * BATCH * NHEAD * 8; it += C.G) {
-        const int g = it >> 10, rem = it & 1023, bh = rem >> 3, chunk = (rem + (it >> 8)) & 7, l2d = 2 * g, L = SEQ >> l2d;
-        const int llin0 = chunk * 256 + wave * 32, l0 = llin0 & (L - 1);
-        bf16* qbase = QKV + (size_t)g * SLAB + ((size_t)bh * SEQ + llin0) * HD;
-        const bf16* kres = qbase + 3 * SLAB - (size_t)l0 * HD; const bf16* vres = qbase + 6 * SLAB - (size_t)l0 * HD;
-        __syncthreads();
-        if (tid < 192) { const int dist = tid - 32; ext[tid] = (dist >= 0 && dist <= 128) ? bt[(g * 16 + (bh & 15)) * 132 + dist] : -1e30f; }
-        __syncthreads();
+    for (int i = tid; i < 48 * 192; i += 512) { const int gh = i / 192, dist = i - gh * 192 - 32; ext[i] = (dist >= 0 && dist <= 128) ? bt[gh * 132 + dist] : -1e30f; }
+    __syncthreads();
+    const int total = NGRP * BATCH * NHEAD * 8;
+    int it = blockIdx.x;
+    if (it >= total) return;
+    AttnUnit cu = attn_unit(QKV, it, wave), nu = cu;
+    v4u qfn[4], kfn[4], vvn[4];
+#define AT_LOADKV(U, KB) do { const bf16* kblk_ = (U).kres + (size_t)(KB) * HD; const bf16* vblk_ = (U).vres + (size_t)(KB) * HD; \
+        _Pragma("unroll") for (int i_ = 0; i_ < 4; ++i_) { vvn[i_] = *(const v4u*)(vblk_ + (8 * i_ + crow8) * HD + cch * 8); kfn[i_] = *(const v4u*)(kblk_ + (8 * i_ + crow8) * HD + cch * 8); } } while (0)
+#define AT_LOADQ(U) do { _Pragma("unroll") for (int i_ = 0; i_ < 4; ++i_) qfn[i_] = *(const v4u*)((U).qbase + (8 * i_ + crow8) * HD + cch * 8); } while (0)
+#define AT_TILE2FRAG(RAW, FR) do { _Pragma("unroll") for (int i_ = 0; i_ < 4; ++i_) *(LAS v4u*)(kt + (8 * i_ + crow8) * 128 + ((cch ^ crow8) << 4)) = RAW[i_]; \
+        _Pragma("unroll") for (int s_ = 0; s_ < 4; ++s_) FR[s_] = *(const LAS bf16x8v*)(kt + r32 * 128 + (((2 * s_ + hh) ^ (r32 & 7)) << 4)); } while (0)
+    AT_LOADQ(cu); AT_LOADKV(cu, cu.l0);
+    for (;;) {
         bf16x8v qf[4];
-#pragma unroll
-        for (int s = 0; s < 4; ++s) qf[s] = *(const bf16x8v*)(qbase + r32 * HD + 16 * s + 8 * hh);
+        AT_TILE2FRAG(qfn, qf);
         f32x16 o0, o1;
 #pragma unroll
         for (int e = 0; e < 16; ++e) { o0[e] = 0.f; o1[e] = 0.f; }
         float mrow = -1e30f, lsum = 0.f;
-        const int kb_lo = (l0 - 128) > 0 ? (l0 - 128) : 0;
-        for (int kb = l0; kb >= kb_lo; kb -= 32) {
-            const bf16* kblk = kres + (size_t)kb * HD; const bf16* vblk = vres + (size_t)kb * HD;
-            v4u vv[4];
-#pragma unroll
-            for (int i = 0; i < 4; ++i) vv[i] = *(const v4u*)(vblk + (lane >> 1) * HD + (lane & 1) * 32 + 8 * i);
-            bf16x8v kf[4];
-#pragma unroll
-            for (int s = 0; s < 4; ++s) kf[s] = *(const bf16x8v*)(kblk + r32 * HD + 16 * s + 8 * hh);
-#pragma unroll
-            for (int i = 0; i < 4; ++i) *(LAS v4u*)(vt + (lane & 1) * 2048 + (lane >> 1) * 64 + 16 * i) = vv[i];
+        const bool has_next = (it + C.G) < total;
+        for (int kb = cu.l0; kb >= cu.kb_lo; kb -= 32) {
+            v4u vv[4], kraw[4]; bf16x8v kf[4];
+#pragma unroll
+            for (int i = 0; i < 4; ++i) { vv[i] = vvn[i]; kraw[i] = kfn[i]; }
+            if (kb - 32 >= cu.kb_lo) { AT_LOADKV(cu, kb - 32); }
+            else if (has_next) { nu = attn_unit(QKV, it + C.G, wave); AT_LOADQ(nu); AT_LOADKV(nu, nu.l0); }
+#pragma unroll
+            for (int i = 0; i < 4; ++i) *(LAS v4u*)(vt + (cch >> 2) * 2048 + (8 * i + crow8) * 64 + (cch & 3) * 16) = vv[i];
+            AT_TILE2FRAG(kraw, kf);
             f32x16 p;
 #pragma unroll
             for (int e = 0; e < 16; ++e) p[e] = 0.f;
 #pragma unroll
             for (int s = 0; s < 4; ++s) p = __builtin_amdgcn_mfma_f32_32x32x16_bf16(kf[s], qf[s], p, 0, 0, 0);
-            const int eb = l0 + r32 - kb - 4 * hh + 32;
+            const int eb = cu.eoff + cu.l0 + r32 - kb - 4 * hh + 32;
             float bm = -1e30f;
 #pragma unroll
             for (int e = 0; e < 16; ++e) { p[e] += ext[eb - ((e & 3) + 8 * (e >> 2))]; bm = fmaxf(bm, p[e]); }
@@ -684,18 +714,24 @@
             }
         }
         const float ltot = lsum + __shfl_xor(lsum, 32), inv = 1.f / ltot;
-        bf16* orow = qbase + r32 * HD;
-        if (!dry)
 #pragma unroll
         for (int q = 0; q < 4; ++q) {
             v2u w0, w1;
             w0.x = pg8::cvt_pk_bf16(o0[4 * q] * inv, o0[4 * q + 1] * inv); w0.y = pg8::cvt_pk_bf16(o0[4 * q + 2] * inv, o0[4 * q + 3] * inv);
             w1.x = pg8::cvt_pk_bf16(o1[4 * q] * inv, o1[4 * q + 1] * inv); w1.y = pg8::cvt_pk_bf16(o1[4 * q + 2] * inv, o1[4 * q + 3] * inv);
-            *(v2u*)(orow + 8 * q + 4 * hh) = w0; *(v2u*)(orow + 32 + 8 * q + 4 * hh) = w1;
+            *(LAS v2u*)(kt + r32 * 128 + ((q ^ (r32 & 7)) << 4) + 8 * hh) = w0; *(LAS v2u*)(kt + r32 * 128 + (((4 + q) ^ (r32 & 7)) << 4) + 8 * hh) = w1;
         }
-        if (hh == 0) { const int llin = llin0 + r32, rres = llin >> (11 - l2d), l = llin & (L - 1), t = (l << l2d) + rres, row = (bh >> 4) * SEQ + t;
-            LSE[((size_t)g * M + row) * 16 + (bh & 15)] = mrow + log2f(ltot); }
-    }
+        if (!dry)
+#pragma unroll
+        for (int i = 0; i < 4; ++i) { const v4u w = *(const LAS v4u*)(kt + (8 * i + crow8) * 128 + ((cch ^ crow8) << 4)); *(v4u*)(cu.qbase + (8 * i + crow8) * HD + cch * 8) = w; }
+        if (hh == 0) { const int l2d = 2 * cu.g, L = SEQ >> l2d, llin = cu.llin0 + r32, rres = llin >> (11 - l2d), l = llin & (L - 1), t = (l << l2d) + rres, row = (cu.bh >> 4) * SEQ + t;
+            LSE[((size_t)cu.g * M + row) * 16 + (cu.bh & 15)] = mrow + log2f(ltot); }
+        if (!has_next) break;
+        it += C.G; cu = nu;
+    }
+#undef AT_LOADKV
+#undef AT_LOADQ
+#undef AT_TILE2FRAG
 }
 __device__ __forceinline__ void p_merge(const Ctx& C, const Args& a) {
     const bf16* QKV = (const bf16*)(C.ws + WS_QKV); const float* LSE = (const float*)(C.ws + WS_LSE); bf16* ATT = (bf16*)(C.ws + WS_ATT);
@@ -744,7 +780,8 @@
             const bf16* Bt = (const bf16*)(ws + (ph == PH_FFN_IN_0 ? WS_WIN0 : ph == PH_FFN_IN_1 ? WS_WIN1 : ph == PH_FFN_IN_2 ? WS_WIN2 : WS_WIN3));
             bf16* act = (bf16*)(ws + (ph == PH_FFN_IN_3 ? WS_ACT3 : WS_ACT));
             pg8::Gemm g{xb, Bt, M, 2 * FF, D}; pg8::StaticOrder S; S.init(M, 2 * FF, C.G, (int)blockIdx.x);
-            EpiSwiGLU E{ssq, act};
+            fill_rstd(C.lds, S, ssq, C.tid);
+            EpiSwiGLU E{(const LAS float*)(C.lds + RSTD_OFF), act, dry && DUP_SKIP_EPI};
             pg8::gemm_phase<EpiSwiGLU, pg8::StaticOrder, true, true>(C.lds, g, S, E);
         } break;
         case PH_FFN_OUT_0: case PH_FFN_OUT_1: case PH_FFN_OUT_2: case PH_FFN_OUT_3: case PH_RNN_OUT: case PH_WO: {
@@ -762,13 +799,16 @@
         } break;
         case PH_RNN_IN: {
             pg8::Gemm g{xb, (const bf16*)(ws + WS_WRIN), M, 2 * DRNN, D}; pg8::StaticOrder S; S.init(M, 2 * DRNN, C.G, (int)blockIdx.x);
-            EpiRnnIn E{ssq, (bf16*)(ws + WS_G), (bf16*)(ws + WS_U)};
+            fill_rstd(C.lds, S, ssq, C.tid);
+            EpiRnnIn E{(const LAS float*)(C.lds + RSTD_OFF), (bf16*)(ws + WS_G), (bf16*)(ws + WS_U)};
             pg8::gemm_phase<EpiRnnIn, pg8::StaticOrder, true, true>(C.lds, g, S, E);
         } break;
         case PH_RNN_MID: p_rnn_mid(C, args); break;
         case PH_QKV: {
             pg8::Gemm g{xb, (const bf16*)(ws + WS_WQKV), M, NQKV, D}; pg8::StaticOrder S; S.init(M, NQKV, C.G, (int)blockIdx.x);
-            EpiQKV E{ssq, args.in[I_QGAIN], args.in[I_KGAIN], (bf16*)(ws + WS_QKV)};
+            if (C.tid < 128) ((LAS float*)(C.lds + GAIN_OFF))[C.tid] = (C.tid < 64) ? args.in[I_QGAIN][C.tid] * (0.125f * LOG2E) : args.in[I_KGAIN][C.tid - 64];
+            fill_rstd(C.lds, S, ssq, C.tid);
+            EpiQKV E{(const LAS float*)(C.lds + RSTD_OFF), (const LAS float*)(C.lds + GAIN_OFF), (bf16*)(ws + WS_QKV), dry && DUP_SKIP_EPI};
             pg8::gemm_phase<EpiQKV, pg8::StaticOrder, true, true>(C.lds, g, S, E);
         } break;
         case PH_ATTN: p_attn(C, dry); break;
```

Result: faster. 1.894 ms (-4.0%).
